# Kernel optimization log

Measured on AMD Instinct MI355X. Metric: run time of the kernel, lower is better.

Reference implementation:

```python
"""Two consecutive layers of a conditioned, chunk-causal hybrid encoder trunk.

Each layer has two sub-layers:
  1. a token-mixing sub-layer with three parallel mixers on the same normalised input:
     differential attention, HGRN2 and RWKV-7 time mixing;
  2. a SwiGLU channel mixer.
Every sub-layer uses an adaLN-modulated RMSNorm and a gated residual add, driven by c.

Inputs:
  x         (BATCH, SEQ, D_MODEL) float32
  c         (BATCH, D_MODEL) float32
  positions (BATCH, SEQ) int32
  per-layer parameters, stacked over DEPTH
Output:
  (BATCH, SEQ, D_MODEL)
"""
import math
import jax
import jax.numpy as jnp
from jax import lax
import numpy as np

D_MODEL = 1024
BATCH = 32
SEQ = 2048
DEPTH = 2

CHUNK = 64
Q_BLOCK = 128
ROPE_THETA = 10000.0
NORM_EPS = 1e-6

DA_HEADS = 4
DA_QK_DIM = 64
DA_V_DIM = 2 * DA_QK_DIM
DA_WIDTH = DA_HEADS * DA_V_DIM

HG_HEADS = 4
HG_DIM = 128
HG_WIDTH = HG_HEADS * HG_DIM

RW_HEADS = 8
RW_DIM = 64
RW_WIDTH = RW_HEADS * RW_DIM
RW_DECAY_LORA = 64
RW_A_LORA = 64
RW_V_LORA = 32
RW_GATE_LORA = 128
RW_GN_EPS = 64e-5
RW_COLS = (RW_WIDTH, RW_WIDTH, RW_WIDTH, RW_DECAY_LORA, RW_A_LORA, RW_GATE_LORA)
RW_SHIFT_WIDTH = sum(RW_COLS)
RW_SPLIT_IDX = tuple(np.cumsum(RW_COLS)[:-1].tolist())

N_BRANCHES = 3
FFN_HIDDEN = -(-8 * D_MODEL // (3 * 256)) * 256
ADA_WIDTH = 6 * D_MODEL

COL_SIZES = (
    2 * DA_HEADS * DA_QK_DIM, 2 * DA_HEADS * DA_QK_DIM, DA_WIDTH,
    HG_WIDTH, HG_WIDTH, HG_WIDTH, HG_WIDTH,
    RW_SHIFT_WIDTH,
    N_BRANCHES * D_MODEL,
)
IN_COLS = sum(COL_SIZES)
SPLIT_IDX = tuple(np.cumsum(COL_SIZES)[:-1].tolist())


def rms_norm(x, w, eps=NORM_EPS):
    xf = x.astype(jnp.float32)
    y = xf * lax.rsqrt(jnp.mean(xf * xf, axis=-1, keepdims=True) + eps)
    return (y * w.astype(jnp.float32)).astype(x.dtype)


def rope_tables(positions):
    inv_freq = ROPE_THETA ** (-jnp.arange(0, DA_QK_DIM, 2, dtype=jnp.float32) / DA_QK_DIM)
    ang = positions.astype(jnp.float32)[..., None] * inv_freq
    return jnp.cos(ang), jnp.sin(ang)


def apply_rope(x, cos, sin):
    cos = cos[:, :, None, None, :]
    sin = sin[:, :, None, None, :]
    x1, x2 = jnp.split(x, 2, axis=-1)
    return jnp.concatenate([x1 * cos - x2 * sin, x2 * cos + x1 * sin], axis=-1)


def diff_attention(q, k, v, cos, sin, lam_vecs, subln_w, layer_idx):
    """Differential attention with the block-causal chunk mask.

    Shapes: q, k (B, S, 512); v (B, S, 512). Returns (B, S, DA_WIDTH).
    """
    Bn, Sn = q.shape[0], q.shape[1]
    q = apply_rope(q.reshape(Bn, Sn, DA_HEADS, 2, DA_QK_DIM).astype(jnp.float32), cos, sin) * (DA_QK_DIM ** -0.5)
    k = apply_rope(k.reshape(Bn, Sn, DA_HEADS, 2, DA_QK_DIM).astype(jnp.float32), cos, sin)
    v = v.reshape(Bn, Sn, DA_HEADS, DA_V_DIM).astype(jnp.float32)
    lam_init = 0.8 - 0.6 * math.exp(-0.3 * layer_idx)
    lv = lam_vecs.astype(jnp.float32)
    lam = jnp.exp(jnp.sum(lv[0] * lv[1])) - jnp.exp(jnp.sum(lv[2] * lv[3])) + lam_init
    outs = []
    for blk in range(Sn // Q_BLOCK):
        start = blk * Q_BLOCK
        end = start + Q_BLOCK
        s = jnp.einsum('bqhme,bkhme->bhmqk', q[:, start:end], k[:, :end])
        q_chunk = (start + jnp.arange(Q_BLOCK)) // CHUNK
        k_chunk = jnp.arange(end) // CHUNK
        allowed = k_chunk[None, :] <= q_chunk[:, None]
        p = jax.nn.softmax(jnp.where(allowed, s, -jnp.inf), axis=-1)
        pd = p[:, :, 0] - lam * p[:, :, 1]
        outs.append(jnp.einsum('bhqk,bkhd->bqhd', pd, v[:, :end]))
    o = jnp.concatenate(outs, axis=1)
    o = rms_norm(o, subln_w) * (1.0 - lam_init)
    return o.reshape(Bn, Sn, DA_WIDTH)


def hgrn2(f_pre, i_in, q_in, g_in, lb, norm_w):
    """HGRN2 recurrence in chunkwise form.

    Recurrence: S_t = diag(f_t) S_{t-1} + (1 - f_t) i_t^T, with output o_t = S_t^T q_t.
    Inputs are (B, S, 512). Returns (B, S, HG_WIDTH).
    """
    Bn, Sn = f_pre.shape[0], f_pre.shape[1]
    nc = Sn // CHUNK
    z = f_pre.astype(jnp.float32)
    lb = lb.astype(jnp.float32)
    log_f = jnp.logaddexp(jnp.log(lb), jnp.log1p(-lb) + jax.nn.log_sigmoid(z))
    key = (1.0 - lb) * jax.nn.sigmoid(-z)

    def to_chunks(t):
        return t.astype(jnp.float32).reshape(Bn, nc, CHUNK, HG_HEADS, HG_DIM).transpose(1, 0, 3, 2, 4)

    causal = jnp.tril(jnp.ones((CHUNK, CHUNK), dtype=bool))

    def chunk_step(state, inp):
        qc, kc, vc, lfc = inp
        b = jnp.cumsum(lfc, axis=2)
        rel = jnp.where(causal[:, :, None], b[:, :, :, None, :] - b[:, :, None, :, :], -jnp.inf)
        scores = jnp.einsum('bhqd,bhkd,bhqkd->bhqk', qc, kc, jnp.exp(rel))
        o_intra = jnp.einsum('bhqk,bhkv->bhqv', scores, vc)
        o_inter = jnp.einsum('bhqd,bhdv->bhqv', qc * jnp.exp(b), state)
        b_last = b[:, :, -1:, :]
        new_state = jnp.exp(b_last)[:, :, 0, :, None] * state + jnp.einsum(
            'bhkd,bhkv->bhdv', kc * jnp.exp(b_last - b), vc)
        return new_state, o_intra + o_inter

    s0 = jnp.zeros((Bn, HG_HEADS, HG_DIM, HG_DIM), jnp.float32)
    _, o = lax.scan(chunk_step, s0, (to_chunks(q_in), to_chunks(key), to_chunks(i_in), to_chunks(log_f)))
    o = o.transpose(1, 0, 3, 2, 4).reshape(Bn, Sn, HG_HEADS, HG_DIM)
    g = jax.nn.silu(g_in.astype(jnp.float32)).reshape(Bn, Sn, HG_HEADS, HG_DIM)
    return (rms_norm(o, norm_w) * g).reshape(Bn, Sn, HG_WIDTH)


def rwkv7(u, mu, w0, w2, a0, a2, g2, k_k, k_a, r_k, gn_w, gn_b, v_first, v_res):
    """RWKV-7 time mixing on the branch's slice of the combined projection.

    Input u is (B, S, RW_SHIFT_WIDTH). Returns the branch output (B, S, RW_WIDTH) and v_first.
    """
    Bn, Sn = u.shape[0], u.shape[1]
    u = u.astype(jnp.float32)
    u_prev = jnp.pad(u, ((0, 0), (1, 0), (0, 0)))[:, :-1]
    u = u + (u_prev - u) * mu
    r, k, v, w_lo, a_lo, g_lo = jnp.split(u, RW_SPLIT_IDX, axis=-1)
    w = -jax.nn.softplus(-(w0 + jnp.tanh(w_lo) @ w2)) - 0.5
    decay = jnp.exp(-jnp.exp(w))
    a = jax.nn.sigmoid(a0 + a_lo @ a2)
    g = jax.nn.sigmoid(g_lo) @ g2
    if v_res is None:
        v_first = v
    else:
        v0, v1, v2 = v_res
        v = v + (v_first - v) * jax.nn.sigmoid(v0 + (v @ v1) @ v2)

    def heads(t):
        return t.reshape(Bn, Sn, RW_HEADS, RW_DIM)

    kk = heads(k * k_k)
    kk = kk * lax.rsqrt(jnp.maximum(jnp.sum(kk * kk, axis=-1, keepdims=True), 1e-24))
    k = k * (1.0 + (a - 1.0) * k_a)
    r_h, k_h, v_h, w_h, a_h = heads(r), heads(k), heads(v), heads(decay), heads(a)

    def step(state, inp):
        r_t, w_t, k_t, v_t, kk_t, a_t = inp
        sa = jnp.einsum('bhvk,bhk->bhv', state, -kk_t)
        state = (state * w_t[:, :, None, :] + sa[..., None] * (kk_t * a_t)[:, :, None, :]
                 + v_t[..., None] * k_t[:, :, None, :])
        return state, jnp.einsum('bhvk,bhk->bhv', state, r_t)

    s0 = jnp.zeros((Bn, RW_HEADS, RW_DIM, RW_DIM), jnp.float32)
    xs = tuple(t.transpose(1, 0, 2, 3) for t in (r_h, w_h, k_h, v_h, kk, a_h))
    _, o = lax.scan(step, s0, xs)
    o = o.transpose(1, 0, 2, 3)
    mean = jnp.mean(o, axis=-1, keepdims=True)
    var = jnp.mean(jnp.square(o - mean), axis=-1, keepdims=True)
    o = (o - mean) * lax.rsqrt(var + RW_GN_EPS) * gn_w.reshape(RW_HEADS, RW_DIM) + gn_b.reshape(RW_HEADS, RW_DIM)
    o = o + jnp.sum(r_h * k_h * r_k, axis=-1, keepdims=True) * v_h
    return o.reshape(Bn, Sn, RW_WIDTH) * g, v_first


def setup_inputs(seed: int = 0) -> dict:
    key = jax.random.key(seed)
    keys = jax.random.split(key, 40)
    counter = [0]

    def nk():
        counter[0] += 1
        return keys[counter[0] - 1]

    def normal(shape, scale):
        return jax.random.normal(nk(), shape, jnp.float32) * scale

    L, D = DEPTH, D_MODEL
    x = normal((BATCH, SEQ, D), 1.0)
    c = normal((BATCH, D), 1.0)
    offset = jax.random.randint(nk(), (BATCH, 1), 0, 1024, dtype=jnp.int32)
    positions = offset + jnp.arange(SEQ, dtype=jnp.int32)[None, :]
    return {
        "x": x,
        "c": c,
        "positions": positions,
        "ada_w": normal((L, D, ADA_WIDTH), 0.5 * D ** -0.5),
        "ada_b": normal((L, ADA_WIDTH), 0.01),
        "norm_mix_w": 1.0 + normal((L, D), 0.05),
        "norm_ffn_w": 1.0 + normal((L, D), 0.05),
        "w_in": normal((L, D, IN_COLS), D ** -0.5),
        "da_lambda": normal((L, 4, DA_QK_DIM), 0.1),
        "da_subln_w": 1.0 + normal((L, DA_V_DIM), 0.05),
        "hg_lb": normal((L, HG_WIDTH), 0.5),
        "hg_norm_w": 1.0 + normal((L, HG_DIM), 0.05),
        "rw_mu": jax.random.uniform(nk(), (L, RW_SHIFT_WIDTH), jnp.float32, 0.0, 1.0),
        "rw_w0": jax.random.uniform(nk(), (L, RW_WIDTH), jnp.float32, -6.0, -1.0),
        "rw_w2": normal((L, RW_DECAY_LORA, RW_WIDTH), RW_DECAY_LORA ** -0.5),
        "rw_a0": normal((L, RW_WIDTH), 0.1),
        "rw_a2": normal((L, RW_A_LORA, RW_WIDTH), RW_A_LORA ** -0.5),
        "rw_g2": normal((L, RW_GATE_LORA, RW_WIDTH), RW_GATE_LORA ** -0.5),
        "rw_k_k": 0.85 + normal((L, RW_WIDTH), 0.05),
        "rw_k_a": 1.0 + normal((L, RW_WIDTH), 0.05),
        "rw_r_k": normal((L, RW_HEADS, RW_DIM), 0.1),
        "rw_gn_w": 1.0 + normal((L, RW_WIDTH), 0.05),
        "rw_gn_b": normal((L, RW_WIDTH), 0.01),
        "rw_v0": normal((L - 1, RW_WIDTH), 0.1),
        "rw_v1": normal((L - 1, RW_WIDTH, RW_V_LORA), RW_WIDTH ** -0.5),
        "rw_v2": normal((L - 1, RW_V_LORA, RW_WIDTH), RW_V_LORA ** -0.5),
        "w_branch_a": normal((L, DA_WIDTH, D), DA_WIDTH ** -0.5),
        "w_branch_b": normal((L, HG_WIDTH, D), HG_WIDTH ** -0.5),
        "w_branch_c": normal((L, RW_WIDTH, D), RW_WIDTH ** -0.5),
        "w_out": normal((L, D, D), D ** -0.5),
        "ffn_w_in": normal((L, D, 2 * FFN_HIDDEN), D ** -0.5),
        "ffn_w_out": normal((L, FFN_HIDDEN, D), FFN_HIDDEN ** -0.5),
        "final_norm_w": 1.0 + normal((D,), 0.05),
    }


def reference(x, c, positions, ada_w, ada_b, norm_mix_w, norm_ffn_w, w_in, da_lambda, da_subln_w,
              hg_lb, hg_norm_w, rw_mu, rw_w0, rw_w2, rw_a0, rw_a2, rw_g2, rw_k_k, rw_k_a, rw_r_k,
              rw_gn_w, rw_gn_b, rw_v0, rw_v1, rw_v2, w_branch_a, w_branch_b, w_branch_c, w_out,
              ffn_w_in, ffn_w_out, final_norm_w):
    dt = x.dtype
    cos, sin = rope_tables(positions)
    lb_all = jnp.cumsum(jax.nn.softmax(hg_lb.astype(jnp.float32), axis=0), axis=0)
    lb_all = lb_all - lb_all[0]
    c_act = jax.nn.silu(c.astype(jnp.float32))
    v_first = None
    for l in range(DEPTH):
        ada = c_act @ ada_w[l].astype(jnp.float32) + ada_b[l].astype(jnp.float32)
        shift1, scale1, gate1, shift2, scale2, gate2 = [t[:, None, :] for t in jnp.split(ada, 6, axis=-1)]

        h = rms_norm(x, norm_mix_w[l]).astype(jnp.float32) * (1.0 + scale1) + shift1
        u = h.astype(dt) @ w_in[l]
        da_q, da_k, da_v, hg_f, hg_i, hg_q, hg_g, rw_u, gates = jnp.split(u, SPLIT_IDX, axis=-1)
        o_a = diff_attention(da_q, da_k, da_v, cos, sin, da_lambda[l], da_subln_w[l], l)
        o_b = hgrn2(hg_f, hg_i, hg_q, hg_g, lb_all[l], hg_norm_w[l])
        v_res = None if l == 0 else (rw_v0[l - 1], rw_v1[l - 1], rw_v2[l - 1])
        o_c, v_first = rwkv7(rw_u, rw_mu[l], rw_w0[l], rw_w2[l], rw_a0[l], rw_a2[l], rw_g2[l],
                             rw_k_k[l], rw_k_a[l], rw_r_k[l], rw_gn_w[l], rw_gn_b[l], v_first, v_res)
        g_a, g_b, g_c = jnp.split(jax.nn.sigmoid(gates.astype(jnp.float32)), N_BRANCHES, axis=-1)
        merged = g_a * (o_a @ w_branch_a[l]) + g_b * (o_b @ w_branch_b[l]) + g_c * (o_c @ w_branch_c[l])
        mix = merged.astype(dt) @ w_out[l]
        x = x + (gate1 * mix).astype(dt)

        h = rms_norm(x, norm_ffn_w[l]).astype(jnp.float32) * (1.0 + scale2) + shift2
        gate_h, up_h = jnp.split(h.astype(dt) @ ffn_w_in[l], 2, axis=-1)
        ffn = (jax.nn.silu(gate_h) * up_h) @ ffn_w_out[l]
        x = x + (gate2 * ffn).astype(dt)
    return rms_norm(x, final_norm_w)
```

## Files before the change

### kernel.hip

```cpp
#include <hip/hip_runtime.h>
#include <hip/hip_cooperative_groups.h>
#include <stdint.h>
#include <cstdio>
namespace cg = cooperative_groups;

typedef unsigned short bf16_t;
typedef short bf16x8 __attribute__((ext_vector_type(8)));
typedef float f32x4 __attribute__((ext_vector_type(4)));
typedef float f32x2 __attribute__((ext_vector_type(2)));
#define DEV __device__ __forceinline__
#define PHASE __device__ __forceinline__

#ifndef SINGLE_LAUNCH
#define SINGLE_LAUNCH 1
#endif

constexpr int T_TOK = 65536, DM = 1024, SEQ = 2048, US = 4864, ADAW = 6144, FFH = 2816;
constexpr size_t WIN = 0, WBA = 8650752, WBB = 9175040, WBC = 9699328, WOUT = 10223616, WFI = 11272192,
                 WFO = 17039360, WLAYER = 19922944;
constexpr int SMEM_BYTES = 80896;
constexpr int NPHASE = 20;

struct Params {
  const float* x; const float* c; const int* pos;
  const float *ada_w, *ada_b, *norm_mix_w, *norm_ffn_w, *w_in, *da_lambda, *da_subln_w, *hg_lb, *hg_norm_w;
  const float *rw_mu, *rw_w0, *rw_w2, *rw_a0, *rw_a2, *rw_g2, *rw_k_k, *rw_k_a, *rw_r_k, *rw_gn_w, *rw_gn_b;
  const float *rw_v0, *rw_v1, *rw_v2, *w_br_a, *w_br_b, *w_br_c, *w_out, *ffn_w_in, *ffn_w_out, *final_norm_w;
  float* out;
  bf16_t* wt; float* ada; bf16_t* h; bf16_t* u; bf16_t* vT; bf16_t* vfirst; float* vlo; unsigned* counters;
};

DEV unsigned short f2bf(float f) { unsigned u = __float_as_uint(f); u += 0x7FFFu + ((u >> 16) & 1u); return (unsigned short)(u >> 16); }
DEV float bf2f(unsigned short h) { return __uint_as_float(((unsigned)h) << 16); }
DEV unsigned pack2(float a, float b) { return (unsigned)f2bf(a) | ((unsigned)f2bf(b) << 16); }
DEV float sigm(float x) { return 1.f / (1.f + __expf(-x)); }
DEV float lo16(unsigned v) { return __uint_as_float(v << 16); }
DEV float hi16(unsigned v) { return __uint_as_float(v & 0xFFFF0000u); }
#define UNPACK8(v, f) { f[0]=lo16(v.x); f[1]=hi16(v.x); f[2]=lo16(v.y); f[3]=hi16(v.y); f[4]=lo16(v.z); f[5]=hi16(v.z); f[6]=lo16(v.w); f[7]=hi16(v.w); }
#define PACK8(f) make_uint4(pack2(f[0],f[1]), pack2(f[2],f[3]), pack2(f[4],f[5]), pack2(f[6],f[7]))
template <int CTRL> DEV float dpp(float x) { return __int_as_float(__builtin_amdgcn_update_dpp(0, __float_as_int(x), CTRL, 0xF, 0xF, true)); }
DEV float red8_sum(float x) { x += dpp<0xB1>(x); x += dpp<0x4E>(x); x += dpp<0x141>(x); return x; }
DEV float red16_sum(float x) { x = red8_sum(x); x += dpp<0x140>(x); return x; }
DEV float red16_max(float x) { x = fmaxf(x, dpp<0xB1>(x)); x = fmaxf(x, dpp<0x4E>(x)); x = fmaxf(x, dpp<0x141>(x)); x = fmaxf(x, dpp<0x140>(x)); return x; }
DEV float wave_sum(float x) {
#pragma unroll
  for (int o = 32; o >= 1; o >>= 1) x += __shfl_xor(x, o, 64);
  return x;
}
DEV int opaque_tid() { int t = threadIdx.x; asm volatile("" : "+v"(t)); return t; }
DEV bf16x8 as_frag(uint4 v) { union { uint4 u; bf16x8 b; } c; c.u = v; return c.b; }
#define MFMA(a, b, c) __builtin_amdgcn_mfma_f32_16x16x32_bf16(a, b, c, 0, 0, 0)

template <int NT>
DEV void gemm_tile(const int tid, const bf16_t* A, int lda, const bf16_t* B, int ldb, int K, char* smem,
                   f32x4 (&acc)[4][NT]) {
  constexpr int BN = NT * 32;
  constexpr int LS = 64;
  bf16_t* As = (bf16_t*)smem;
  bf16_t* Bs = As + 2 * 128 * LS;
  const int lane = tid & 63, wave = tid >> 6, wr = wave >> 1, wc = wave & 1;
  const int fr = lane & 15, fq = lane >> 4;
  constexpr int NB = BN * 8 / 256;
#pragma unroll
  for (int m = 0; m < 4; ++m)
#pragma unroll
    for (int n = 0; n < NT; ++n) acc[m][n] = (f32x4){0.f, 0.f, 0.f, 0.f};
  const int nk = K >> 6;
  const int lrow = tid >> 3, lcc = tid & 7;
  const bf16_t* Ap = A + (size_t)lrow * lda + ((lcc ^ (lrow & 7)) * 8);
  const bf16_t* Bp = B + (size_t)lrow * ldb + ((lcc ^ (lrow & 7)) * 8);
  const size_t a32 = (size_t)32 * lda, b32 = (size_t)32 * ldb;
  const int rofs0 = (fq ^ (fr & 7)) * 8, rofs1 = rofs0 ^ 32;
#define GT_DMA(buf, koff)                                                                                    \
  {                                                                                                          \
    bf16_t* Ad = As + (buf) * 128 * LS + tid * 8;                                                            \
    bf16_t* Bd = Bs + (buf) * BN * LS + tid * 8;                                                             \
    _Pragma("unroll") for (int i = 0; i < 4; ++i)                                                            \
      __builtin_amdgcn_global_load_lds((const unsigned*)(Ap + i * a32 + (koff)), (unsigned*)(Ad + i * 32 * LS), 16, 0, 0); \
    _Pragma("unroll") for (int i = 0; i < NB; ++i)                                                           \
      __builtin_amdgcn_global_load_lds((const unsigned*)(Bp + i * b32 + (koff)), (unsigned*)(Bd + i * 32 * LS), 16, 0, 0); \
  }
  GT_DMA(0, 0)
  asm volatile("s_waitcnt vmcnt(0)" ::: "memory");
  __syncthreads();
  for (int kt = 0; kt < nk; ++kt) {
    const int buf = kt & 1;
    if (kt + 1 < nk) GT_DMA(buf ^ 1, (kt + 1) * 64)
    const bf16_t* Ab = As + buf * 128 * LS + (wr * 64 + fr) * LS;
    const bf16_t* Bb = Bs + buf * BN * LS + (wc * (NT * 16) + fr) * LS;
#pragma unroll
    for (int ks = 0; ks < 2; ++ks) {
      const int ro = ks ? rofs1 : rofs0;
      bf16x8 af[4], bfr[NT];
#pragma unroll
      for (int m = 0; m < 4; ++m) af[m] = *(const bf16x8*)(Ab + m * 16 * LS + ro);
#pragma unroll
      for (int n = 0; n < NT; ++n) bfr[n] = *(const bf16x8*)(Bb + n * 16 * LS + ro);
#pragma unroll
      for (int m = 0; m < 4; ++m)
#pragma unroll
        for (int n = 0; n < NT; ++n) acc[m][n] = MFMA(af[m], bfr[n], acc[m][n]);
    }
    asm volatile("s_waitcnt vmcnt(0)" ::: "memory");
    __syncthreads();
  }
#undef GT_DMA
}

template <int NT>
DEV void stage_acc(const int tid, float* Cs, const f32x4 (&acc)[4][NT]) {
  constexpr int LDC = NT * 32 + 4;
  const int lane = tid & 63, wave = tid >> 6, wr = wave >> 1, wc = wave & 1, fr = lane & 15, fq = lane >> 4;
#pragma unroll
  for (int m = 0; m < 4; ++m)
#pragma unroll
    for (int n = 0; n < NT; ++n)
#pragma unroll
      for (int j = 0; j < 4; ++j) Cs[(wr * 64 + m * 16 + fq * 4 + j) * LDC + wc * (NT * 16) + n * 16 + fr] = acc[m][n][j];
}

DEV void gemm_tile256(const int tid, const bf16_t* A, int lda, const bf16_t* B, int ldb, int K, char* smem,
                      f32x4 (&acc)[8][4]) {
  bf16_t* As = (bf16_t*)smem;
  bf16_t* Bs = As + 3 * 8192;
  const int lane = tid & 63, wave = tid >> 6, wr = wave >> 1, wc = wave & 1;
  const int fr = lane & 15, fq = lane >> 4;
#pragma unroll
  for (int m = 0; m < 8; ++m)
#pragma unroll
    for (int n = 0; n < 4; ++n) acc[m][n] = (f32x4){0.f, 0.f, 0.f, 0.f};
  const int nk = K >> 5;
  const int drow = tid >> 2, dphys = tid & 3, dg = (0 - (tid >> 4)) & 3;
  const bf16_t* Ap = A + (size_t)drow * lda + ((dphys ^ dg) * 8);
  const bf16_t* Bp = B + (size_t)drow * ldb + ((dphys ^ dg) * 8);
  const size_t a64 = (size_t)64 * lda, b64 = (size_t)64 * ldb;
  const int rofs = (fq ^ ((0 - (fr >> 2)) & 3)) * 8;
#define G2_DMA(st, kk)                                                                                        \
  {                                                                                                           \
    bf16_t* Ad = As + (st) * 8192 + tid * 8;                                                                  \
    bf16_t* Bd = Bs + (st) * 4096 + tid * 8;                                                                  \
    _Pragma("unroll") for (int i = 0; i < 4; ++i)                                                             \
      __builtin_amdgcn_global_load_lds((const unsigned*)(Ap + i * a64 + (kk) * 32), (unsigned*)(Ad + i * 2048), 16, 0, 0); \
    _Pragma("unroll") for (int i = 0; i < 2; ++i)                                                             \
      __builtin_amdgcn_global_load_lds((const unsigned*)(Bp + i * b64 + (kk) * 32), (unsigned*)(Bd + i * 2048), 16, 0, 0); \
  }
  G2_DMA(0, 0)
  G2_DMA(1, 1)
  int st = 0;
  for (int kt = 0; kt < nk; ++kt) {
    if (kt + 1 < nk) asm volatile("s_waitcnt vmcnt(6)" ::: "memory");
    else asm volatile("s_waitcnt vmcnt(0)" ::: "memory");
    __builtin_amdgcn_s_barrier();
    asm volatile("" ::: "memory");
    const int s2 = (st >= 1) ? st - 1 : 2;
    const bool pf = (kt + 2 < nk);
    bf16_t* Ad = As + s2 * 8192 + tid * 8;
    bf16_t* Bd = Bs + s2 * 4096 + tid * 8;
    const bf16_t* Asrc = Ap + (kt + 2) * 32;
    const bf16_t* Bsrc = Bp + (kt + 2) * 32;
    const bf16_t* Ab = As + st * 8192 + (wr * 128 + fr) * 32 + rofs;
    const bf16_t* Bb = Bs + st * 4096 + (wc * 64 + fr) * 32 + rofs;
    bf16x8 bfr[4], af[4];
#pragma unroll
    for (int n = 0; n < 4; ++n) bfr[n] = *(const bf16x8*)(Bb + n * 512);
#pragma unroll
    for (int m = 0; m < 4; ++m) af[m] = *(const bf16x8*)(Ab + m * 512);
#pragma unroll
    for (int m = 0; m < 8; ++m) {
#pragma unroll
      for (int n = 0; n < 4; ++n) acc[m][n] = MFMA(af[m & 3], bfr[n], acc[m][n]);
      if (m + 4 < 8) af[m & 3] = *(const bf16x8*)(Ab + (m + 4) * 512);
      if (pf) {
        if (m < 4) __builtin_amdgcn_global_load_lds((const unsigned*)(Asrc + m * a64), (unsigned*)(Ad + m * 2048), 16, 0, 0);
        else if (m < 6) __builtin_amdgcn_global_load_lds((const unsigned*)(Bsrc + (m - 4) * b64), (unsigned*)(Bd + (m - 4) * 2048), 16, 0, 0);
      }
      __builtin_amdgcn_sched_barrier(0);
    }
    st = (st == 2) ? 0 : st + 1;
  }
#undef G2_DMA
  __syncthreads();
}

template <int PS>
DEV void stage_half(const int tid, float* Cs, const f32x4 (&acc)[8][4]) {
  const int lane = tid & 63, wave = tid >> 6, wr = wave >> 1, wc = wave & 1, fr = lane & 15, fq = lane >> 4;
#pragma unroll
  for (int m = 0; m < 4; ++m)
#pragma unroll
    for (int n = 0; n < 4; ++n)
#pragma unroll
      for (int j = 0; j < 4; ++j) Cs[(wr * 64 + m * 16 + fq * 4 + j) * 132 + wc * 64 + n * 16 + fr] = acc[PS * 4 + m][n][j];
}
#define RMAP(r, ps) ((((r) >> 6) << 7) + (ps) * 64 + ((r) & 63))

DEV bool tile_for(int it, int nM, int nN, int& tm, int& tn) {
  const int nx = gridDim.x >> 3;
  const int xcd = blockIdx.x & 7, local = blockIdx.x >> 3;
  const long id = ((long)it * 8 + xcd) * nx + local;
  if (local >= nx || id >= (long)nM * nN) return false;
  const int per_group = 8 * nN;
  const int g = (int)(id / per_group), r = (int)(id % per_group);
  tn = r >> 3; tm = g * 8 + (r & 7);
  return true;
}

PHASE void phase_prep(const Params& p, char* smem) {
  const int tid = opaque_tid();
  if (blockIdx.x == 0 && tid < 8) p.counters[tid] = 0u;
  if (blockIdx.x == 0) for (int i = tid; i < 3456; i += 256) p.counters[256 + i] = 0u;
  float* tile = (float*)smem;
  const int NCONV = 2 * 4864, NADA = 192;
  for (int item0 = blockIdx.x; item0 < NCONV + NADA; item0 += gridDim.x) {
    const int item = (item0 < NADA) ? (NCONV + item0) : (item0 - NADA);
    if (item < NCONV) {
      const int l = item / 4864; int r = item % 4864;
      const float* src; int K, Nsrc, nT, perm = 0; size_t dst;
      if (r < 2112) { src = p.w_in + (size_t)l * 1024 * 8448; K = 1024; Nsrc = 8448; dst = WIN; nT = 132; }
      else if (r < 2240) { r -= 2112; src = p.w_br_a + (size_t)l * 512 * 1024; K = 512; Nsrc = 1024; dst = WBA; nT = 16; }
      else if (r < 2368) { r -= 2240; src = p.w_br_b + (size_t)l * 512 * 1024; K = 512; Nsrc = 1024; dst = WBB; nT = 16; }
      else if (r < 2496) { r -= 2368; src = p.w_br_c + (size_t)l * 512 * 1024; K = 512; Nsrc = 1024; dst = WBC; nT = 16; }
      else if (r < 2752) { r -= 2496; src = p.w_out + (size_t)l * 1024 * 1024; K = 1024; Nsrc = 1024; dst = WOUT; nT = 16; }
      else if (r < 4160) { r -= 2752; src = p.ffn_w_in + (size_t)l * 1024 * 5632; K = 1024; Nsrc = 5632; dst = WFI; nT = 88; perm = 1; }
      else { r -= 4160; src = p.ffn_w_out + (size_t)l * 2816 * 1024; K = 2816; Nsrc = 1024; dst = WFO; nT = 16; }
      const int kt = r / nT, nt = r % nT;
      const int colbase = perm ? ((nt & 1) * FFH + 64 * (nt >> 1)) : nt * 64;
      __syncthreads();
#pragma unroll
      for (int i = 0; i < 16; ++i) {
        const int k = i * 4 + (tid >> 6), j = tid & 63;
        tile[k * 65 + j] = src[(size_t)(kt * 64 + k) * Nsrc + colbase + j];
      }
      __syncthreads();
      const int row = tid >> 2, kc = (tid & 3) * 16;
      float f[16];
#pragma unroll
      for (int i = 0; i < 16; ++i) f[i] = tile[(kc + i) * 65 + row];
      bf16_t* d = p.wt + (size_t)l * WLAYER + dst + (size_t)(nt * 64 + row) * K + kt * 64 + kc;
      *(uint4*)d = make_uint4(pack2(f[0], f[1]), pack2(f[2], f[3]), pack2(f[4], f[5]), pack2(f[6], f[7]));
      *(uint4*)(d + 8) = make_uint4(pack2(f[8], f[9]), pack2(f[10], f[11]), pack2(f[12], f[13]), pack2(f[14], f[15]));
    } else {
      const int a = item - NCONV;
      const int l = a / 96, r = a % 96, ntile = r >> 2, bg = r & 3;
      float* cact = (float*)smem;
      __syncthreads();
      for (int i = tid; i < 8 * 1024; i += 256) {
        const float cv = p.c[(size_t)(bg * 8 + (i >> 10)) * DM + (i & 1023)];
        cact[i] = cv * sigm(cv);
      }
      __syncthreads();
      const int n = ntile * 256 + tid;
      const float* W = p.ada_w + (size_t)l * DM * ADAW + n;
      float acc[8];
#pragma unroll
      for (int b = 0; b < 8; ++b) acc[b] = 0.f;
      for (int k0 = 0; k0 < DM; k0 += 16) {
        float w[16];
#pragma unroll
        for (int kk = 0; kk < 16; ++kk) w[kk] = W[(size_t)(k0 + kk) * ADAW];
#pragma unroll
        for (int kk = 0; kk < 16; ++kk)
#pragma unroll
          for (int b = 0; b < 8; ++b) acc[b] += cact[b * 1024 + k0 + kk] * w[kk];
      }
      const float bias = p.ada_b[l * ADAW + n];
#pragma unroll
      for (int b = 0; b < 8; ++b) p.ada[((size_t)l * 32 + bg * 8 + b) * ADAW + n] = acc[b] + bias;
    }
  }
}

PHASE void phase_norm(const float* __restrict__ x, const float* __restrict__ w, const float* __restrict__ ada_l,
                    int shift_off, int scale_off, bf16_t* __restrict__ h) {
  const int tid = opaque_tid();
  const int lane = tid & 63, wave = tid >> 6;
  for (int row = blockIdx.x * 4 + wave; row < T_TOK; row += gridDim.x * 4) {
    const float* xr = x + (size_t)row * DM;
    float4 v[4]; float ss = 0.f;
#pragma unroll
    for (int i = 0; i < 4; ++i) { v[i] = *(const float4*)(xr + i * 256 + lane * 4); ss += v[i].x * v[i].x + v[i].y * v[i].y + v[i].z * v[i].z + v[i].w * v[i].w; }
    ss = wave_sum(ss);
    const float rstd = rsqrtf(ss * (1.f / DM) + 1e-6f);
    const float* ad = ada_l + (size_t)(row / SEQ) * ADAW;
#pragma unroll
    for (int i = 0; i < 4; ++i) {
      const int col = i * 256 + lane * 4;
      const float4 ww = *(const float4*)(w + col), sc = *(const float4*)(ad + scale_off + col), sh = *(const float4*)(ad + shift_off + col);
      const float o0 = v[i].x * rstd * ww.x * (1.f + sc.x) + sh.x, o1 = v[i].y * rstd * ww.y * (1.f + sc.y) + sh.y;
      const float o2 = v[i].z * rstd * ww.z * (1.f + sc.z) + sh.z, o3 = v[i].w * rstd * ww.w * (1.f + sc.w) + sh.w;
      *(uint2*)(h + (size_t)row * DM + col) = make_uint2(pack2(o0, o1), pack2(o2, o3));
    }
  }
}

PHASE void phase_final(float* __restrict__ x, const float* __restrict__ w) {
  const int tid = opaque_tid();
  const int lane = tid & 63, wave = tid >> 6;
  for (int row = blockIdx.x * 4 + wave; row < T_TOK; row += gridDim.x * 4) {
    float* xr = x + (size_t)row * DM;
    float4 v[4]; float ss = 0.f;
#pragma unroll
    for (int i = 0; i < 4; ++i) { v[i] = *(const float4*)(xr + i * 256 + lane * 4); ss += v[i].x * v[i].x + v[i].y * v[i].y + v[i].z * v[i].z + v[i].w * v[i].w; }
    ss = wave_sum(ss);
    const float rstd = rsqrtf(ss * (1.f / DM) + 1e-6f);
#pragma unroll
    for (int i = 0; i < 4; ++i) {
      const int col = i * 256 + lane * 4;
      const float4 ww = *(const float4*)(w + col);
      *(float4*)(xr + col) = make_float4(v[i].x * rstd * ww.x, v[i].y * rstd * ww.y, v[i].z * rstd * ww.z, v[i].w * rstd * ww.w);
    }
  }
}

PHASE void phase_gemm_in(const Params& p, int l, char* smem) {
  const bf16_t* Wt = p.wt + (size_t)l * WLAYER + WIN;
  float* Cs = (float*)smem;
  const int tid = opaque_tid();
  for (int it = 0;; ++it) {
    int tm, tn;
    if (!tile_for(it, 256, 42, tm, tn)) break;
    f32x4 acc[8][4];
    gemm_tile256(tid, p.h + (size_t)tm * 256 * DM, DM, Wt + (size_t)tn * 128 * DM, DM, DM, smem, acc);
    const size_t row0 = (size_t)tm * 256;
#pragma unroll
    for (int ps = 0; ps < 2; ++ps) {
      if (ps == 0) stage_half<0>(tid, Cs, acc); else stage_half<1>(tid, Cs, acc);
      __syncthreads();
      if (tn < 8) {
        const float qs = (tn < 4) ? 0.125f : 1.f;
        const int ch = tid & 15, g = ch >> 3, cc = ch & 7;
        if (cc < 4) {
#pragma unroll 1
          for (int i = 0; i < 8; ++i) {
            const int r = (tid >> 4) + i * 16;
            const size_t grow = row0 + RMAP(r, ps);
            const float pos = (float)p.pos[grow];
            const float* c1 = Cs + r * 132 + g * 64 + cc * 8;
            float o1[8], o2[8];
#pragma unroll
            for (int e = 0; e < 8; ++e) {
              const float x1 = c1[e], x2 = c1[32 + e];
              const float inv = exp2f(-(float)(cc * 8 + e) * 0.41524101186092029f);
              float rev = pos * inv * 0.15915494309189535f;
              rev -= rintf(rev);
              const float sn = __builtin_amdgcn_sinf(rev), cs = __builtin_amdgcn_cosf(rev);
              o1[e] = (x1 * cs - x2 * sn) * qs; o2[e] = (x2 * cs + x1 * sn) * qs;
            }
            bf16_t* d = p.u + grow * US + tn * 128 + g * 64 + cc * 8;
            *(uint4*)d = PACK8(o1);
            *(uint4*)(d + 32) = PACK8(o2);
          }
        }
      } else if (tn < 12) {
        const int b = (int)(row0 / SEQ), s0 = (int)(row0 % SEQ), vc0 = (tn - 8) * 128;
        const int rch = tid & 15;
#pragma unroll 1
        for (int i = 0; i < 8; ++i) {
          const int c = (tid >> 4) + i * 16;
          float f[8];
#pragma unroll
          for (int j = 0; j < 8; ++j) f[j] = Cs[(rch * 8 + j) * 132 + c];
          *(uint4*)(p.vT + ((size_t)b * 512 + vc0 + c) * SEQ + s0 + RMAP(rch * 8, ps)) = PACK8(f);
        }
      } else {
        const int ch = tid & 15;
#pragma unroll 1
        for (int i = 0; i < 8; ++i) {
          const int r = (tid >> 4) + i * 16;
          const float4 a = *(const float4*)(Cs + r * 132 + ch * 8), b = *(const float4*)(Cs + r * 132 + ch * 8 + 4);
          *(uint4*)(p.u + (row0 + RMAP(r, ps)) * US + tn * 128 - 512 + ch * 8) = make_uint4(pack2(a.x, a.y), pack2(a.z, a.w), pack2(b.x, b.y), pack2(b.z, b.w));
        }
      }
      __syncthreads();
    }
  }
}

PHASE void phase_vlo(const Params& p, int l, char* smem) {
  float* vs = (float*)smem;
  const int tid = opaque_tid();
  const float* mu = p.rw_mu + (size_t)l * 1792 + 1024;
  const float* v1 = p.rw_v1;
  for (int item = blockIdx.x; item < T_TOK / 32; item += gridDim.x) {
    const size_t tok0 = (size_t)item * 32;
    __syncthreads();
#pragma unroll 1
    for (int i = 0; i < 8; ++i) {
      const int c = tid + i * 256;
      const int t = c >> 6, cc = c & 63;
      const size_t tok = tok0 + t;
      const uint4 cur = *(const uint4*)(p.u + tok * US + 3072 + 1024 + cc * 8);
      uint4 prv = make_uint4(0, 0, 0, 0);
      if ((tok % SEQ) != 0) prv = *(const uint4*)(p.u + (tok - 1) * US + 3072 + 1024 + cc * 8);
      float a[8], b[8];
      UNPACK8(cur, a); UNPACK8(prv, b);
#pragma unroll
      for (int e = 0; e < 8; ++e) vs[t * 512 + cc * 8 + e] = a[e] + (b[e] - a[e]) * mu[cc * 8 + e];
    }
    __syncthreads();
    const int j = tid & 31, tg = tid >> 5;
    float acc[4] = {0.f, 0.f, 0.f, 0.f};
    for (int k0 = 0; k0 < 512; k0 += 16) {
      float w[16];
#pragma unroll
      for (int kk = 0; kk < 16; ++kk) w[kk] = v1[(k0 + kk) * 32 + j];
#pragma unroll
      for (int kk = 0; kk < 16; ++kk)
#pragma unroll
        for (int i = 0; i < 4; ++i) acc[i] += vs[(tg * 4 + i) * 512 + k0 + kk] * w[kk];
    }
#pragma unroll
    for (int i = 0; i < 4; ++i) p.vlo[(tok0 + tg * 4 + i) * 32 + j] = acc[i];
  }
}

PHASE void att_item(const Params& p, int l, int item, char* smem) {
  const int qc = 31 - (item >> 7);
  const int bh = item & 127, b = bh >> 2, h = bh & 3;
  const int tid = opaque_tid(), lane = tid & 63, wave = tid >> 6, fr = lane & 15, fq = lane >> 4;
  const int m = wave >> 1, rh = wave & 1;
  bf16_t* Ks = (bf16_t*)smem;
  bf16_t* Vt = Ks + 2 * 64 * 64;
  bf16_t* Ps = Vt + 128 * 64;
  float* Ox = (float*)smem;
  const size_t tok0 = (size_t)b * SEQ + (size_t)qc * 64;
  const float* lv = p.da_lambda + (size_t)l * 256;
  float d1 = 0.f, d2 = 0.f;
  for (int i = 0; i < 64; ++i) { d1 += lv[i] * lv[64 + i]; d2 += lv[128 + i] * lv[192 + i]; }
  const float lam_init = 0.8f - 0.6f * __expf(-0.3f * (float)l);
  const float lam = __expf(d1) - __expf(d2) + lam_init;

  bf16x8 qf[2][2];
#pragma unroll
  for (int mt = 0; mt < 2; ++mt)
#pragma unroll
    for (int ks = 0; ks < 2; ++ks)
      qf[mt][ks] = *(const bf16x8*)(p.u + (tok0 + rh * 32 + mt * 16 + fr) * US + h * 128 + m * 64 + ks * 32 + fq * 8);
  f32x4 o[2][8];
  float mx[2][4], ls[2][4];
#pragma unroll
  for (int mt = 0; mt < 2; ++mt) {
#pragma unroll
    for (int n = 0; n < 8; ++n) o[mt][n] = (f32x4){0.f, 0.f, 0.f, 0.f};
#pragma unroll
    for (int j = 0; j < 4; ++j) { mx[mt][j] = -1e30f; ls[mt][j] = 0.f; }
  }
  bf16_t* Pw = Ps + wave * 32 * 72;
  const int drow = tid >> 3, dlog = ((tid & 7) ^ ((tid >> 3) & 7)) * 8;
  const bf16_t* Kg = p.u + ((size_t)b * SEQ + (drow & 63)) * US + 512 + h * 128 + dlog;
  const bf16_t* Vg = p.vT + ((size_t)b * 512 + h * 128 + drow) * SEQ + dlog;
  const int rsw = fr & 7;
#define ATT_DMA_K(kt_)                                                                                              \
  _Pragma("unroll") for (int i = 0; i < 4; ++i)                                                                     \
    __builtin_amdgcn_global_load_lds((const unsigned*)(Kg + ((size_t)(kt_) * 64 + (i & 1) * 32) * US + (i >> 1) * 64), \
                                     (unsigned*)(Ks + tid * 8 + i * 2048), 16, 0, 0);
#define ATT_DMA_V(kt_)                                                                                              \
  _Pragma("unroll") for (int i = 0; i < 4; ++i)                                                                     \
    __builtin_amdgcn_global_load_lds((const unsigned*)(Vg + (size_t)(i * 32) * SEQ + (kt_) * 64),                  \
                                     (unsigned*)(Vt + tid * 8 + i * 2048), 16, 0, 0);
  __syncthreads();
  ATT_DMA_K(0)
  for (int kt = 0; kt <= qc; ++kt) {
    asm volatile("s_waitcnt vmcnt(0)" ::: "memory");
    __syncthreads();
    ATT_DMA_V(kt)
    f32x4 s[2][4];
#pragma unroll
    for (int mt = 0; mt < 2; ++mt)
#pragma unroll
      for (int n = 0; n < 4; ++n) s[mt][n] = (f32x4){0.f, 0.f, 0.f, 0.f};
#pragma unroll
    for (int ks = 0; ks < 2; ++ks)
#pragma unroll
      for (int n = 0; n < 4; ++n) {
        const bf16x8 kf = *(const bf16x8*)(Ks + (m * 64 + n * 16 + fr) * 64 + (((ks * 4 + fq) ^ rsw) * 8));
#pragma unroll
        for (int mt = 0; mt < 2; ++mt) s[mt][n] = MFMA(qf[mt][ks], kf, s[mt][n]);
      }
#pragma unroll
    for (int mt = 0; mt < 2; ++mt)
#pragma unroll
      for (int j = 0; j < 4; ++j) {
        float tmax = fmaxf(fmaxf(s[mt][0][j], s[mt][1][j]), fmaxf(s[mt][2][j], s[mt][3][j]));
        tmax = red16_max(tmax);
        const float mnew = fmaxf(mx[mt][j], tmax);
        const float alpha = __expf(mx[mt][j] - mnew);
        float rs = 0.f;
#pragma unroll
        for (int n = 0; n < 4; ++n) {
          const float pv = __expf(s[mt][n][j] - mnew);
          rs += pv;
          Pw[(mt * 16 + fq * 4 + j) * 72 + n * 16 + fr] = f2bf(pv);
        }
        rs = red16_sum(rs);
        ls[mt][j] = ls[mt][j] * alpha + rs;
        mx[mt][j] = mnew;
#pragma unroll
        for (int n = 0; n < 8; ++n) o[mt][n][j] *= alpha;
      }
    asm volatile("s_waitcnt vmcnt(0)" ::: "memory");
    __syncthreads();
    if (kt < qc) { ATT_DMA_K(kt + 1) }
#pragma unroll
    for (int ks = 0; ks < 2; ++ks) {
      bf16x8 pf[2];
#pragma unroll
      for (int mt = 0; mt < 2; ++mt) pf[mt] = *(const bf16x8*)(Pw + (mt * 16 + fr) * 72 + ks * 32 + fq * 8);
#pragma unroll
      for (int n = 0; n < 8; ++n) {
        const bf16x8 vf = *(const bf16x8*)(Vt + (n * 16 + fr) * 64 + (((ks * 4 + fq) ^ rsw) * 8));
#pragma unroll
        for (int mt = 0; mt < 2; ++mt) o[mt][n] = MFMA(pf[mt], vf, o[mt][n]);
      }
    }
  }
#undef ATT_DMA_K
#undef ATT_DMA_V
  __syncthreads();
#pragma unroll
  for (int mt = 0; mt < 2; ++mt)
#pragma unroll
    for (int j = 0; j < 4; ++j) {
      const float inv = 1.f / ls[mt][j];
#pragma unroll
      for (int n = 0; n < 8; ++n) o[mt][n][j] *= inv;
    }
  if (m == 1) {
#pragma unroll
    for (int mt = 0; mt < 2; ++mt)
#pragma unroll
      for (int n = 0; n < 8; ++n)
#pragma unroll
        for (int j = 0; j < 4; ++j) Ox[(rh * 32 + mt * 16 + fq * 4 + j) * 132 + n * 16 + fr] = o[mt][n][j];
  }
  __syncthreads();
  if (m == 0) {
    const float* sw = p.da_subln_w + (size_t)l * 128;
    float wv[8];
#pragma unroll
    for (int n = 0; n < 8; ++n) wv[n] = sw[n * 16 + fr] * (1.f - lam_init);
#pragma unroll
    for (int mt = 0; mt < 2; ++mt)
#pragma unroll
      for (int j = 0; j < 4; ++j) {
        float ss = 0.f;
        float d[8];
#pragma unroll
        for (int n = 0; n < 8; ++n) {
          d[n] = o[mt][n][j] - lam * Ox[(rh * 32 + mt * 16 + fq * 4 + j) * 132 + n * 16 + fr];
          ss += d[n] * d[n];
        }
        ss = red16_sum(ss);
        const float rstd = rsqrtf(ss * (1.f / 128.f) + 1e-6f);
        bf16_t* dst = p.u + (tok0 + rh * 32 + mt * 16 + fq * 4 + j) * US + h * 128 + fr;
#pragma unroll
        for (int n = 0; n < 8; ++n) dst[n * 16] = f2bf(d[n] * rstd * wv[n]);
      }
  }
  __syncthreads();
}

PHASE void hgrn_item(const Params& p, int l, int item, char* smem) {
  const int b = item >> 2, h = item & 3;
  const int tid = opaque_tid(), lane = tid & 63, wave = tid >> 6, fr = lane & 15, fq = lane >> 4;
  bf16_t* Qs = (bf16_t*)smem;
  bf16_t* Kn = Qs + 32 * 136;
  bf16_t* KT = Kn + 32 * 136;
  bf16_t* VT = KT + 128 * 40;
  bf16_t* Ps = VT + 128 * 40;
  bf16_t* ST = Ps + 32 * 40;
  float* lfb = (float*)ST;
  float* red = (float*)(ST + 128 * 136);
  float* blast = red + 64;
  const int t_ = tid >> 3, d0 = (tid & 7) * 16;
  float lbv[16];
#pragma unroll
  for (int i = 0; i < 16; ++i) {
    const int c = h * 128 + d0 + i;
    lbv[i] = (l == 0) ? 0.f : sigm(p.hg_lb[512 + c] - p.hg_lb[c]);
  }
  f32x4 S[2][8];
#pragma unroll
  for (int mm = 0; mm < 2; ++mm)
#pragma unroll
    for (int n = 0; n < 8; ++n) S[mm][n] = (f32x4){0.f, 0.f, 0.f, 0.f};
  const float* nw = p.hg_norm_w + (size_t)l * 128;

  for (int ch = 0; ch < 64; ++ch) {
    const size_t tok0 = (size_t)b * SEQ + (size_t)ch * 32;
    __syncthreads();
    float qv[16], kv[16];
    {
      const bf16_t* base = p.u + (tok0 + t_) * US + h * 128 + d0;
      float zv[16], iv[16];
      { const uint4 a = *(const uint4*)(base + 1024), c = *(const uint4*)(base + 1024 + 8); float* z0 = zv; float* z1 = zv + 8; UNPACK8(a, z0); UNPACK8(c, z1); }
      { const uint4 a = *(const uint4*)(base + 1536), c = *(const uint4*)(base + 1536 + 8); float* z0 = iv; float* z1 = iv + 8; UNPACK8(a, z0); UNPACK8(c, z1); }
      { const uint4 a = *(const uint4*)(base + 2048), c = *(const uint4*)(base + 2048 + 8); float* z0 = qv; float* z1 = qv + 8; UNPACK8(a, z0); UNPACK8(c, z1); }
#pragma unroll
      for (int i = 0; i < 16; ++i) {
        const float z = zv[i], lb = lbv[i];
        const float ez = __expf(-fabsf(z));
        float lf;
        if (lb > 0.f) {
          const float sg = (z >= 0.f) ? 1.f / (1.f + ez) : ez / (1.f + ez);
          lf = __logf(lb + (1.f - lb) * sg);
        } else {
          lf = -(fmaxf(-z, 0.f) + __logf(1.f + ez));
        }
        const float sgn = (z >= 0.f) ? ez / (1.f + ez) : 1.f / (1.f + ez);
        kv[i] = (1.f - lb) * sgn;
        lfb[t_ * 128 + d0 + i] = lf;
        VT[(d0 + i) * 40 + t_] = f2bf(iv[i]);
      }
    }
    __syncthreads();
    if (tid < 128) {
      float v[32];
#pragma unroll
      for (int t = 0; t < 32; ++t) v[t] = lfb[t * 128 + tid];
      float bsum = 0.f;
#pragma unroll
      for (int t = 0; t < 32; ++t) { bsum += v[t]; lfb[t * 128 + tid] = bsum; }
      blast[tid] = bsum;
    }
    __syncthreads();
    {
      float qo[16], ko[16];
#pragma unroll
      for (int i = 0; i < 16; ++i) {
        const float bb = lfb[t_ * 128 + d0 + i];
        qo[i] = qv[i] * __expf(bb);
        ko[i] = kv[i] * __expf(fminf(-bb, 80.f));
        KT[(d0 + i) * 40 + t_] = f2bf(ko[i]);
      }
      float* q0 = qo; float* q1 = qo + 8; float* k0 = ko; float* k1 = ko + 8;
      *(uint4*)(Qs + t_ * 136 + d0) = PACK8(q0);
      *(uint4*)(Qs + t_ * 136 + d0 + 8) = PACK8(q1);
      *(uint4*)(Kn + t_ * 136 + d0) = PACK8(k0);
      *(uint4*)(Kn + t_ * 136 + d0 + 8) = PACK8(k1);
    }
    __syncthreads();
#pragma unroll
    for (int mm = 0; mm < 2; ++mm)
#pragma unroll
      for (int n = 0; n < 8; ++n)
        *(uint2*)(ST + (n * 16 + fr) * 136 + wave * 32 + mm * 16 + fq * 4) =
            make_uint2(pack2(S[mm][n][0], S[mm][n][1]), pack2(S[mm][n][2], S[mm][n][3]));
    {
      const int mt = wave >> 1, nt = wave & 1;
      f32x4 sc = (f32x4){0.f, 0.f, 0.f, 0.f};
#pragma unroll
      for (int ks = 0; ks < 4; ++ks) {
        const bf16x8 a = *(const bf16x8*)(Qs + (mt * 16 + fr) * 136 + ks * 32 + fq * 8);
        const bf16x8 bb = *(const bf16x8*)(Kn + (nt * 16 + fr) * 136 + ks * 32 + fq * 8);
        sc = MFMA(a, bb, sc);
      }
#pragma unroll
      for (int j = 0; j < 4; ++j) {
        const int t = mt * 16 + fq * 4 + j, key = nt * 16 + fr;
        Ps[t * 40 + key] = f2bf(key <= t ? sc[j] : 0.f);
      }
    }
    __syncthreads();
    {
      const int mt = wave & 1, nb = (wave >> 1) * 4;
      f32x4 oo[4];
#pragma unroll
      for (int n = 0; n < 4; ++n) oo[n] = (f32x4){0.f, 0.f, 0.f, 0.f};
      {
        const bf16x8 a = *(const bf16x8*)(Ps + (mt * 16 + fr) * 40 + fq * 8);
#pragma unroll
        for (int n = 0; n < 4; ++n) {
          const bf16x8 bb = *(const bf16x8*)(VT + ((nb + n) * 16 + fr) * 40 + fq * 8);
          oo[n] = MFMA(a, bb, oo[n]);
        }
      }
#pragma unroll
      for (int ks = 0; ks < 4; ++ks) {
        const bf16x8 a = *(const bf16x8*)(Qs + (mt * 16 + fr) * 136 + ks * 32 + fq * 8);
#pragma unroll
        for (int n = 0; n < 4; ++n) {
          const bf16x8 bb = *(const bf16x8*)(ST + ((nb + n) * 16 + fr) * 136 + ks * 32 + fq * 8);
          oo[n] = MFMA(a, bb, oo[n]);
        }
      }
#pragma unroll
      for (int j = 0; j < 4; ++j) {
        float ss = 0.f;
#pragma unroll
        for (int n = 0; n < 4; ++n) ss += oo[n][j] * oo[n][j];
        ss = red16_sum(ss);
        if (fr == 0) red[(mt * 16 + fq * 4 + j) * 2 + (wave >> 1)] = ss;
      }
      __syncthreads();
#pragma unroll
      for (int j = 0; j < 4; ++j) {
        const int t = mt * 16 + fq * 4 + j;
        const float rstd = rsqrtf((red[t * 2] + red[t * 2 + 1]) * (1.f / 128.f) + 1e-6f);
        bf16_t* gp = p.u + (tok0 + t) * US + 2560 + h * 128 + nb * 16 + fr;
#pragma unroll
        for (int n = 0; n < 4; ++n) {
          const float g = bf2f(gp[n * 16]);
          gp[n * 16] = f2bf(oo[n][j] * rstd * nw[(nb + n) * 16 + fr] * (g * sigm(g)));
        }
      }
    }
    {
      bf16x8 af[2];
#pragma unroll
      for (int mm = 0; mm < 2; ++mm) af[mm] = *(const bf16x8*)(KT + (wave * 32 + mm * 16 + fr) * 40 + fq * 8);
#pragma unroll
      for (int n = 0; n < 8; ++n) {
        const bf16x8 bb = *(const bf16x8*)(VT + (n * 16 + fr) * 40 + fq * 8);
#pragma unroll
        for (int mm = 0; mm < 2; ++mm) S[mm][n] = MFMA(af[mm], bb, S[mm][n]);
      }
#pragma unroll
      for (int mm = 0; mm < 2; ++mm)
#pragma unroll
        for (int j = 0; j < 4; ++j) {
          const float e = __expf(blast[wave * 32 + mm * 16 + fq * 4 + j]);
#pragma unroll
          for (int n = 0; n < 8; ++n) S[mm][n][j] *= e;
        }
    }
  }
  __syncthreads();
}

DEV uint4 rw_act(const uint4 cur, const uint4 prv, const float* mul8, int mode) {
  const float4 m0 = *(const float4*)(mul8), m1 = *(const float4*)(mul8 + 4);
  const float mm[8] = {m0.x, m0.y, m0.z, m0.w, m1.x, m1.y, m1.z, m1.w};
  float a[8], b[8], o[8];
  UNPACK8(cur, a); UNPACK8(prv, b);
#pragma unroll
  for (int e = 0; e < 8; ++e) {
    float v = a[e] + (b[e] - a[e]) * mm[e];
    if (mode == 1) { const float t = __expf(-2.f * fabsf(v)); const float th = (1.f - t) / (1.f + t); v = (v >= 0.f) ? th : -th; }
    else if (mode == 2) v = sigm(v);
    o[e] = v;
  }
  return PACK8(o);
}
DEV bf16x8 rw_bfrag(const float* W, int k0, int col) {
  float o[8];
#pragma unroll
  for (int e = 0; e < 8; ++e) o[e] = W[(size_t)(k0 + e) * 512 + col];
  return as_frag(PACK8(o));
}

PHASE void rwkv_item(const Params& p, int l, int item, char* smem) {
  const int b = item >> 3, h = item & 7;
  const int tid = opaque_tid(), lane = tid & 63, wave = tid >> 6, fr = lane & 15, fq = lane >> 4;
  float* R = (float*)smem;
  float* K = R + 2048; float* KK = K + 2048; float* W = KK + 2048; float* BB = W + 2048;
  float* V = BB + 2048; float* G = V + 2048; float* O = G + 2048;
  float* cst = O + 2048;
  float* mul = cst + 512;
  bf16_t* rawL = (bf16_t*)smem;
  float* vloL = (float*)(smem + 17424);
  const float* mu = p.rw_mu + (size_t)l * 1792;
  const int hc_n = h * 64 + wave * 16 + fr;
  bf16x8 w2f[2], a2f[2], g2f[4], v2f;
#pragma unroll
  for (int ks = 0; ks < 2; ++ks) {
    w2f[ks] = rw_bfrag(p.rw_w2 + (size_t)l * 64 * 512, ks * 32 + fq * 8, hc_n);
    a2f[ks] = rw_bfrag(p.rw_a2 + (size_t)l * 64 * 512, ks * 32 + fq * 8, hc_n);
  }
#pragma unroll
  for (int ks = 0; ks < 4; ++ks) g2f[ks] = rw_bfrag(p.rw_g2 + (size_t)l * 128 * 512, ks * 32 + fq * 8, hc_n);
  v2f = w2f[0];
  if (l > 0) v2f = rw_bfrag(p.rw_v2, fq * 8, hc_n);
  const float w0c = p.rw_w0[l * 512 + hc_n], a0c = p.rw_a0[l * 512 + hc_n];
  const float v0c = (l > 0) ? p.rw_v0[hc_n] : 0.f;
  const int t_ = tid >> 3, n0 = (tid & 7) * 8;
  __syncthreads();
  if (tid < 64) {
    const int hc = h * 64 + tid;
    cst[tid] = p.rw_k_k[l * 512 + hc]; cst[64 + tid] = p.rw_k_a[l * 512 + hc]; cst[128 + tid] = p.rw_r_k[l * 512 + hc];
    cst[192 + tid] = p.rw_gn_w[l * 512 + hc]; cst[256 + tid] = p.rw_gn_b[l * 512 + hc];
    cst[320 + tid] = mu[hc]; cst[384 + tid] = mu[512 + hc]; cst[448 + tid] = mu[1024 + hc];
  }
  mul[tid] = mu[1536 + tid];
  const float* kkc = cst + n0; const float* kac = cst + 64 + n0; const float* rkc = cst + 128 + n0;
  const float* gnw = cst + 192 + n0; const float* gnb = cst + 256 + n0;
  const float* mur = cst + 320 + n0; const float* muk = cst + 384 + n0; const float* muv = cst + 448 + n0;
  const int kq = lane & 7, row0 = wave * 16 + (lane >> 3), row1 = row0 + 8;
  f32x2 S0p[4], S1p[4];
#pragma unroll
  for (int e = 0; e < 4; ++e) { S0p[e] = (f32x2){0.f, 0.f}; S1p[e] = (f32x2){0.f, 0.f}; }

  uint4 pl0, pl1, pl2, pl3, pl4, pcr, pck, pcv, ppr, ppk, ppv, pvf;
  float4 pvl;
#define RW_PREFETCH(ch_)                                                                                    \
  {                                                                                                         \
    const size_t tk0 = (size_t)b * SEQ + (size_t)(ch_) * 32;                                                 \
    const bf16_t* lb_ = p.u + (tk0 - 1) * US + 3072 + 1536 + (tid & 31) * 8;                                 \
    const int r0_ = tid >> 5;                                                                               \
    pl0 = make_uint4(0, 0, 0, 0); if (!((ch_) == 0 && r0_ == 0)) pl0 = *(const uint4*)(lb_ + (size_t)r0_ * US); \
    pl1 = *(const uint4*)(lb_ + (size_t)(r0_ + 8) * US);                                                     \
    pl2 = *(const uint4*)(lb_ + (size_t)(r0_ + 16) * US);                                                    \
    pl3 = *(const uint4*)(lb_ + (size_t)(r0_ + 24) * US);                                                    \
    pl4 = make_uint4(0, 0, 0, 0); if (tid < 32) pl4 = *(const uint4*)(lb_ + (size_t)32 * US);                \
    const bf16_t* cu_ = p.u + (tk0 + t_) * US + 3072 + h * 64 + n0;                                          \
    pcr = *(const uint4*)cu_; pck = *(const uint4*)(cu_ + 512); pcv = *(const uint4*)(cu_ + 1024);           \
    if ((ch_) == 0 && t_ == 0) { ppr = make_uint4(0, 0, 0, 0); ppk = ppr; ppv = ppr; }                        \
    else { ppr = *(const uint4*)(cu_ - US); ppk = *(const uint4*)(cu_ - US + 512); ppv = *(const uint4*)(cu_ - US + 1024); } \
    if (l > 0) {                                                                                            \
      pvl = *(const float4*)(p.vlo + (tk0 + (tid >> 3)) * 32 + (tid & 7) * 4);                               \
      pvf = *(const uint4*)(p.vfirst + (tk0 + t_) * 512 + h * 64 + n0);                                      \
    } else { pvl = make_float4(0.f, 0.f, 0.f, 0.f); pvf = make_uint4(0, 0, 0, 0); }                          \
  }
  RW_PREFETCH(0)

  for (int ch = 0; ch < 64; ++ch) {
    const size_t tok0 = (size_t)b * SEQ + (size_t)ch * 32;
    __syncthreads();
    {
      const int r0_ = tid >> 5, cc_ = (tid & 31) * 8;
      *(uint4*)(rawL + r0_ * 264 + cc_) = pl0;
      *(uint4*)(rawL + (r0_ + 8) * 264 + cc_) = pl1;
      *(uint4*)(rawL + (r0_ + 16) * 264 + cc_) = pl2;
      *(uint4*)(rawL + (r0_ + 24) * 264 + cc_) = pl3;
      if (tid < 32) *(uint4*)(rawL + 32 * 264 + cc_) = pl4;
      *(float4*)(vloL + (tid >> 3) * 36 + (tid & 7) * 4) = pvl;
    }
    __syncthreads();
    {
      const int cc_ = (tid & 31) * 8, tr = tid >> 5;
      const int mode = (cc_ < 64) ? 1 : ((cc_ < 128) ? 0 : 2);
      uint4 a0, a1, a2, a3;
      a0 = rw_act(*(const uint4*)(rawL + (tr + 1) * 264 + cc_), *(const uint4*)(rawL + tr * 264 + cc_), mul + cc_, mode);
      a1 = rw_act(*(const uint4*)(rawL + (tr + 9) * 264 + cc_), *(const uint4*)(rawL + (tr + 8) * 264 + cc_), mul + cc_, mode);
      a2 = rw_act(*(const uint4*)(rawL + (tr + 17) * 264 + cc_), *(const uint4*)(rawL + (tr + 16) * 264 + cc_), mul + cc_, mode);
      a3 = rw_act(*(const uint4*)(rawL + (tr + 25) * 264 + cc_), *(const uint4*)(rawL + (tr + 24) * 264 + cc_), mul + cc_, mode);
      __syncthreads();
      *(uint4*)(rawL + tr * 264 + cc_) = a0;
      *(uint4*)(rawL + (tr + 8) * 264 + cc_) = a1;
      *(uint4*)(rawL + (tr + 16) * 264 + cc_) = a2;
      *(uint4*)(rawL + (tr + 24) * 264 + cc_) = a3;
    }
    __syncthreads();
#pragma unroll 1
    for (int mt = 0; mt < 2; ++mt) {
      const int row = mt * 16 + fr;
      const bf16_t* ar = rawL + row * 264 + fq * 8;
      f32x4 aw = (f32x4){0.f, 0.f, 0.f, 0.f}, aa = aw, ag = aw, av = aw;
#pragma unroll
      for (int ks = 0; ks < 2; ++ks) {
        aw = MFMA(*(const bf16x8*)(ar + ks * 32), w2f[ks], aw);
        aa = MFMA(*(const bf16x8*)(ar + 64 + ks * 32), a2f[ks], aa);
      }
#pragma unroll
      for (int ks = 0; ks < 4; ++ks) ag = MFMA(*(const bf16x8*)(ar + 128 + ks * 32), g2f[ks], ag);
      if (l > 0) {
        const float4 x0 = *(const float4*)(vloL + row * 36 + fq * 8), x1 = *(const float4*)(vloL + row * 36 + fq * 8 + 4);
        const uint4 pk = make_uint4(pack2(x0.x, x0.y), pack2(x0.z, x0.w), pack2(x1.x, x1.y), pack2(x1.z, x1.w));
        av = MFMA(as_frag(pk), v2f, av);
      }
#pragma unroll
      for (int j = 0; j < 4; ++j) {
        const int t = mt * 16 + fq * 4 + j, n = wave * 16 + fr;
        const float wv = -(w0c + aw[j]);
        const float sp = fmaxf(wv, 0.f) + __logf(1.f + __expf(-fabsf(wv)));
        const float wl = -sp - 0.5f;
        W[t * 64 + n] = __expf(-__expf(wl));
        BB[t * 64 + n] = sigm(a0c + aa[j]);
        G[t * 64 + n] = ag[j];
        if (l > 0) O[t * 64 + n] = sigm(v0c + av[j]);
      }
    }
    __syncthreads();
    {
      const size_t tok = tok0 + t_;
      float cr[8], ck[8], cv[8], pr[8], pk[8], pv[8];
      UNPACK8(pcr, cr); UNPACK8(pck, ck); UNPACK8(pcv, cv);
      UNPACK8(ppr, pr); UNPACK8(ppk, pk); UNPACK8(ppv, pv);
      float kx[8], kkv[8], vs[8], ss = 0.f;
#pragma unroll
      for (int e = 0; e < 8; ++e) {
        R[t_ * 64 + n0 + e] = cr[e] + (pr[e] - cr[e]) * mur[e];
        kx[e] = ck[e] + (pk[e] - ck[e]) * muk[e];
        vs[e] = cv[e] + (pv[e] - cv[e]) * muv[e];
        kkv[e] = kx[e] * kkc[e]; ss += kkv[e] * kkv[e];
      }
      ss = red8_sum(ss);
      const float rn = rsqrtf(fmaxf(ss, 1e-24f));
#pragma unroll
      for (int e = 0; e < 8; ++e) {
        const float a = BB[t_ * 64 + n0 + e];
        const float kn = kkv[e] * rn;
        K[t_ * 64 + n0 + e] = kx[e] * (1.f + (a - 1.f) * kac[e]);
        KK[t_ * 64 + n0 + e] = kn;
        BB[t_ * 64 + n0 + e] = kn * a;
      }
      if (l == 0) {
        *(uint4*)(p.vfirst + tok * 512 + h * 64 + n0) = PACK8(vs);
      } else {
        float vf[8]; UNPACK8(pvf, vf);
#pragma unroll
        for (int e = 0; e < 8; ++e) vs[e] = vs[e] + (vf[e] - vs[e]) * O[t_ * 64 + n0 + e];
      }
#pragma unroll
      for (int e = 0; e < 8; ++e) V[t_ * 64 + n0 + e] = vs[e];
    }
    __syncthreads();
    if (ch + 1 < 64) RW_PREFETCH(ch + 1)
    asm volatile("" ::: "memory");
#pragma unroll 4
    for (int t = 0; t < 32; ++t) {
      const float* base = R + t * 64 + kq * 8;
      const float4 r0 = *(const float4*)(base), r1 = *(const float4*)(base + 4);
      const float4 k0 = *(const float4*)(base + 2048), k1 = *(const float4*)(base + 2048 + 4);
      const float4 q0 = *(const float4*)(base + 4096), q1 = *(const float4*)(base + 4096 + 4);
      const float4 w0 = *(const float4*)(base + 6144), w1 = *(const float4*)(base + 6144 + 4);
      const float4 b0 = *(const float4*)(base + 8192), b1 = *(const float4*)(base + 8192 + 4);
      const float va = V[t * 64 + row0], vb = V[t * 64 + row1];
      const f32x2 rr[4] = {{r0.x, r0.y}, {r0.z, r0.w}, {r1.x, r1.y}, {r1.z, r1.w}};
      const f32x2 ww[4] = {{w0.x, w0.y}, {w0.z, w0.w}, {w1.x, w1.y}, {w1.z, w1.w}};
      const f32x2 kk_[4] = {{k0.x, k0.y}, {k0.z, k0.w}, {k1.x, k1.y}, {k1.z, k1.w}};
      const f32x2 qq[4] = {{q0.x, q0.y}, {q0.z, q0.w}, {q1.x, q1.y}, {q1.z, q1.w}};
      const f32x2 bb[4] = {{b0.x, b0.y}, {b0.z, b0.w}, {b1.x, b1.y}, {b1.z, b1.w}};
      f32x2 a0 = S0p[0] * qq[0], a1 = S1p[0] * qq[0];
#pragma unroll
      for (int e = 1; e < 4; ++e) { a0 += S0p[e] * qq[e]; a1 += S1p[e] * qq[e]; }
      const float sa0 = -red8_sum(a0.x + a0.y), sa1 = -red8_sum(a1.x + a1.y);
      f32x2 sa0v, sa1v, vav, vbv;
      sa0v.x = sa0; sa0v.y = sa0; sa1v.x = sa1; sa1v.y = sa1; vav.x = va; vav.y = va; vbv.x = vb; vbv.y = vb;
      f32x2 o0v = {0.f, 0.f}, o1v = {0.f, 0.f};
#pragma unroll
      for (int e = 0; e < 4; ++e) {
        S0p[e] = S0p[e] * ww[e] + sa0v * bb[e] + vav * kk_[e];
        S1p[e] = S1p[e] * ww[e] + sa1v * bb[e] + vbv * kk_[e];
        o0v += S0p[e] * rr[e]; o1v += S1p[e] * rr[e];
      }
      const float o0 = red8_sum(o0v.x + o0v.y), o1 = red8_sum(o1v.x + o1v.y);
      if (kq == 0) { O[t * 64 + row0] = o0; O[t * 64 + row1] = o1; }
    }
    asm volatile("s_waitcnt vmcnt(0)" ::: "memory");
    __syncthreads();
    {
      const size_t tok = tok0 + t_;
      float ov[8], s1 = 0.f, bon = 0.f;
#pragma unroll
      for (int e = 0; e < 8; ++e) {
        ov[e] = O[t_ * 64 + n0 + e]; s1 += ov[e];
        bon += R[t_ * 64 + n0 + e] * K[t_ * 64 + n0 + e] * rkc[e];
      }
      s1 = red8_sum(s1); bon = red8_sum(bon);
      const float mean = s1 * (1.f / 64.f);
      float s2 = 0.f;
#pragma unroll
      for (int e = 0; e < 8; ++e) { const float d = ov[e] - mean; s2 += d * d; }
      s2 = red8_sum(s2);
      const float rstd = rsqrtf(s2 * (1.f / 64.f) + 64e-5f);
      float y[8];
#pragma unroll
      for (int e = 0; e < 8; ++e)
        y[e] = ((ov[e] - mean) * rstd * gnw[e] + gnb[e] + bon * V[t_ * 64 + n0 + e]) * G[t_ * 64 + n0 + e];
      *(uint4*)(p.u + tok * US + 3072 + h * 64 + n0) = PACK8(y);
    }
  }
#undef RW_PREFETCH
  __syncthreads();
}

PHASE void phase_mix(const Params& p, int l, char* smem) {
  int* sitem = (int*)(smem + SMEM_BYTES - 16);
  const int tid0 = opaque_tid();
  while (true) {
    __syncthreads();
    if (tid0 == 0) *sitem = (int)atomicAdd(p.counters + l * 4 + 0, 1u);
    __syncthreads();
    const int item = *sitem;
    if (item >= 256) break;
    rwkv_item(p, l, item, smem);
  }
  while (true) {
    __syncthreads();
    if (tid0 == 0) *sitem = (int)atomicAdd(p.counters + l * 4 + 1, 1u);
    __syncthreads();
    const int item = *sitem;
    if (item >= 128) break;
    hgrn_item(p, l, item, smem);
  }
  while (true) {
    __syncthreads();
    if (tid0 == 0) *sitem = (int)atomicAdd(p.counters + l * 4 + 2, 1u);
    __syncthreads();
    const int item = *sitem;
    if (item >= 4096) break;
    att_item(p, l, item, smem);
  }
}

DEV void gemm_gates(const int tid, const bf16_t* A, const bf16_t* Wg, int tn, char* smem, unsigned (&Gp)[4][6][2]) {
  bf16_t* As = (bf16_t*)smem;
  bf16_t* Bs = As + 3 * 4096;
  const int lane = tid & 63, wave = tid >> 6, wr = wave >> 1, wc = wave & 1;
  const int fr = lane & 15, fq = lane >> 4;
  f32x4 acc[4][6];
#pragma unroll
  for (int m = 0; m < 4; ++m)
#pragma unroll
    for (int n = 0; n < 6; ++n) acc[m][n] = (f32x4){0.f, 0.f, 0.f, 0.f};
  const int nk = DM >> 5;
  const int drow = tid >> 2, dphys = tid & 3, dg = (0 - (tid >> 4)) & 3;
  const int cofs = (dphys ^ dg) * 8;
  const bf16_t* Ap = A + (size_t)drow * DM + cofs;
  const bf16_t* Bp0; const bf16_t* Bp1; const bf16_t* Bp2;
  {
    int r = drow;
    int wcb = r / 96, br = (r % 96) >> 5, c = r & 31;
    c = (r % 96) & 31;
    Bp0 = Wg + (size_t)(5376 + br * 1024 + tn * 64 + wcb * 32 + c) * DM + cofs;
    r = drow + 64; wcb = r / 96; br = (r % 96) >> 5; c = (r % 96) & 31;
    Bp1 = Wg + (size_t)(5376 + br * 1024 + tn * 64 + wcb * 32 + c) * DM + cofs;
    r = drow + 128; wcb = r / 96; br = (r % 96) >> 5; c = (r % 96) & 31;
    Bp2 = Wg + (size_t)(5376 + br * 1024 + tn * 64 + wcb * 32 + c) * DM + cofs;
  }
  const int rofs = (fq ^ ((0 - (fr >> 2)) & 3)) * 8;
#define GG_DMA(st, kk)                                                                                       \
  {                                                                                                          \
    __builtin_amdgcn_global_load_lds((const unsigned*)(Ap + (kk) * 32), (unsigned*)(As + (st) * 4096 + tid * 8), 16, 0, 0);                     \
    __builtin_amdgcn_global_load_lds((const unsigned*)(Ap + (size_t)64 * DM + (kk) * 32), (unsigned*)(As + (st) * 4096 + tid * 8 + 2048), 16, 0, 0); \
    __builtin_amdgcn_global_load_lds((const unsigned*)(Bp0 + (kk) * 32), (unsigned*)(Bs + (st) * 6144 + tid * 8), 16, 0, 0);                    \
    __builtin_amdgcn_global_load_lds((const unsigned*)(Bp1 + (kk) * 32), (unsigned*)(Bs + (st) * 6144 + tid * 8 + 2048), 16, 0, 0);             \
    __builtin_amdgcn_global_load_lds((const unsigned*)(Bp2 + (kk) * 32), (unsigned*)(Bs + (st) * 6144 + tid * 8 + 4096), 16, 0, 0);             \
  }
  GG_DMA(0, 0)
  GG_DMA(1, 1)
  int st = 0;
  for (int kt = 0; kt < nk; ++kt) {
    if (kt + 1 < nk) asm volatile("s_waitcnt vmcnt(5)" ::: "memory");
    else asm volatile("s_waitcnt vmcnt(0)" ::: "memory");
    __builtin_amdgcn_s_barrier();
    asm volatile("" ::: "memory");
    const int s2 = (st >= 1) ? st - 1 : 2;
    const bf16_t* Ab = As + st * 4096 + (wr * 64 + fr) * 32 + rofs;
    const bf16_t* Bb = Bs + st * 6144 + (wc * 96 + fr) * 32 + rofs;
    bf16x8 bfr[6], af[4];
#pragma unroll
    for (int n = 0; n < 6; ++n) bfr[n] = *(const bf16x8*)(Bb + n * 512);
#pragma unroll
    for (int m = 0; m < 4; ++m) af[m] = *(const bf16x8*)(Ab + m * 512);
    if (kt + 2 < nk) GG_DMA(s2, kt + 2)
#pragma unroll
    for (int m = 0; m < 4; ++m)
#pragma unroll
      for (int n = 0; n < 6; ++n) acc[m][n] = MFMA(af[m], bfr[n], acc[m][n]);
    st = (st == 2) ? 0 : st + 1;
  }
#undef GG_DMA
  __syncthreads();
#pragma unroll
  for (int m = 0; m < 4; ++m)
#pragma unroll
    for (int n = 0; n < 6; ++n) {
      Gp[m][n][0] = pack2(sigm(acc[m][n][0]), sigm(acc[m][n][1]));
      Gp[m][n][1] = pack2(sigm(acc[m][n][2]), sigm(acc[m][n][3]));
    }
}

PHASE void phase_merge(const Params& p, int l, char* smem) {
  const bf16_t* Wl = p.wt + (size_t)l * WLAYER;
  float* Cs = (float*)smem;
  const int tid = opaque_tid();
  for (int it = 0;; ++it) {
    int tm, tn;
    if (!tile_for(it, 512, 16, tm, tn)) break;
    const size_t row0 = (size_t)tm * 128;
    unsigned Gp[4][6][2];
    gemm_gates(tid, p.h + row0 * DM, Wl + WIN, tn, smem, Gp);
    f32x4 acc[4][2], M[4][2];
#pragma unroll
    for (int m = 0; m < 4; ++m)
#pragma unroll
      for (int n = 0; n < 2; ++n) M[m][n] = (f32x4){0.f, 0.f, 0.f, 0.f};
#pragma unroll
    for (int br = 0; br < 3; ++br) {
      const int aoff = (br == 0) ? 0 : (br == 1 ? 2560 : 3072);
      const size_t woff = (br == 0) ? WBA : (br == 1 ? WBB : WBC);
      gemm_tile<2>(tid, p.u + row0 * US + aoff, US, Wl + woff + (size_t)(tn * 64) * 512, 512, 512, smem, acc);
#pragma unroll
      for (int m = 0; m < 4; ++m)
#pragma unroll
        for (int n = 0; n < 2; ++n) {
          M[m][n][0] += lo16(Gp[m][2 * br + n][0]) * acc[m][n][0];
          M[m][n][1] += hi16(Gp[m][2 * br + n][0]) * acc[m][n][1];
          M[m][n][2] += lo16(Gp[m][2 * br + n][1]) * acc[m][n][2];
          M[m][n][3] += hi16(Gp[m][2 * br + n][1]) * acc[m][n][3];
        }
    }
    stage_acc<2>(tid, Cs, M);
    __syncthreads();
    {
      const int ch = tid & 7;
#pragma unroll 1
      for (int i = 0; i < 4; ++i) {
        const int r = (tid >> 3) + i * 32;
        const float4 a = *(const float4*)(Cs + r * 68 + ch * 8), b = *(const float4*)(Cs + r * 68 + ch * 8 + 4);
        *(uint4*)(p.u + (row0 + r) * US + 1024 + tn * 64 + ch * 8) = make_uint4(pack2(a.x, a.y), pack2(a.z, a.w), pack2(b.x, b.y), pack2(b.z, b.w));
      }
    }
    __syncthreads();
  }
}

PHASE void phase_gemm_res(const bf16_t* A, int lda, const bf16_t* Wt, int K, const float* xin, float* xout,
                        const float* ada_l, int gate_off, char* smem) {
  float* Cs = (float*)smem;
  const int tid = opaque_tid();
  for (int it = 0;; ++it) {
    int tm, tn;
    if (!tile_for(it, 256, 8, tm, tn)) break;
    const size_t row0 = (size_t)tm * 256;
    f32x4 acc[8][4];
    gemm_tile256(tid, A + row0 * lda, lda, Wt + (size_t)(tn * 128) * K, K, K, smem, acc);
    const float* gate = ada_l + (size_t)(row0 / SEQ) * ADAW + gate_off + tn * 128;
    const int c4 = (tid & 31) * 4;
    const float4 gv = *(const float4*)(gate + c4);
#pragma unroll
    for (int ps = 0; ps < 2; ++ps) {
      if (ps == 0) stage_half<0>(tid, Cs, acc); else stage_half<1>(tid, Cs, acc);
      __syncthreads();
#pragma unroll 1
      for (int i = 0; i < 16; ++i) {
        const int r = (tid >> 5) + i * 8;
        const float4 cv = *(const float4*)(Cs + r * 132 + c4);
        const size_t off = (row0 + RMAP(r, ps)) * DM + tn * 128 + c4;
        const float4 xv = *(const float4*)(xin + off);
        *(float4*)(xout + off) = make_float4(xv.x + gv.x * cv.x, xv.y + gv.y * cv.y, xv.z + gv.z * cv.z, xv.w + gv.w * cv.w);
      }
      __syncthreads();
    }
  }
}

PHASE void phase_ffn_in(const Params& p, int l, char* smem) {
  const bf16_t* Wt = p.wt + (size_t)l * WLAYER + WFI;
  float* Cs = (float*)smem;
  const int tid = opaque_tid();
  for (int it = 0;; ++it) {
    int tm, tn;
    if (!tile_for(it, 256, 44, tm, tn)) break;
    const size_t row0 = (size_t)tm * 256;
    f32x4 acc[8][4];
    gemm_tile256(tid, p.h + row0 * DM, DM, Wt + (size_t)(tn * 128) * DM, DM, DM, smem, acc);
    const int ch = tid & 7;
#pragma unroll
    for (int ps = 0; ps < 2; ++ps) {
      if (ps == 0) stage_half<0>(tid, Cs, acc); else stage_half<1>(tid, Cs, acc);
      __syncthreads();
#pragma unroll 1
      for (int i = 0; i < 4; ++i) {
        const int r = (tid >> 3) + i * 32;
        const float* cp = Cs + r * 132 + ch * 8;
        float o[8];
#pragma unroll
        for (int e = 0; e < 8; ++e) { const float g = cp[e], uu = cp[64 + e]; o[e] = g * sigm(g) * uu; }
        *(uint4*)(p.u + (row0 + RMAP(r, ps)) * FFH + tn * 64 + ch * 8) = PACK8(o);
      }
      __syncthreads();
    }
  }
}

#define XB_TMO      128
#define XB_XCNT(j)  (256  + 64 * (j))
#define XB_XSUB(j)  (1280 + 64 * (j))
#define XB_XGEN(j)  (2304 + 64 * (j))
#define XB_TOP      3328
#define XB_TOPGEN   3392
#define XCD_BAR_WORDS 3456
#define XB_SPIN_CAP (1u << 18)
#define LAS __attribute__((address_space(3)))
DEV unsigned xb_ld(unsigned* p) { return __hip_atomic_load(p, __ATOMIC_RELAXED, __HIP_MEMORY_SCOPE_AGENT); }
DEV unsigned xb_add(unsigned* p, unsigned v) { return __hip_atomic_fetch_add(p, v, __ATOMIC_RELAXED, __HIP_MEMORY_SCOPE_AGENT); }
DEV unsigned xb_xcc_id() { return (unsigned)__builtin_amdgcn_s_getreg((3 << 11) | 20) & 0xFu; }
#define XB_SPIN(cond, bar) do { unsigned _sp = 0; while (cond) { __builtin_amdgcn_s_sleep(1); \
    if ((++_sp & 255u) == 0u) { if (xb_ld(&(bar)[XB_TMO])) break; if (_sp > XB_SPIN_CAP) { atomicAdd(&(bar)[XB_TMO], 1u); break; } } } } while (0)
struct XcdBarrier { unsigned* bar; unsigned x; volatile LAS unsigned* st; };
DEV XcdBarrier xcd_barrier_post(unsigned* bar, volatile LAS unsigned* st) {
  XcdBarrier b; b.bar = bar; b.x = xb_xcc_id(); b.st = st;
  if (threadIdx.x == 0) (void)xb_add(&bar[XB_XCNT(b.x)], 1u);
  return b;
}
DEV void xcd_barrier_complete(unsigned* bar, unsigned x, unsigned& nloc, unsigned& nx) {
  const unsigned G = gridDim.x * gridDim.y * gridDim.z;
  unsigned sum, cnt, mine, sp = 0u;
  for (;;) {
    sum = 0u; cnt = 0u; mine = 0u;
#pragma unroll
    for (unsigned j = 0; j < 16; ++j) { const unsigned c = xb_ld(&bar[XB_XCNT(j)]); sum += c; cnt += (c > 0u) ? 1u : 0u; mine = (j == x) ? c : mine; }
    if (sum == G) break;
    __builtin_amdgcn_s_sleep(1);
    if ((++sp & 255u) == 0u) { if (xb_ld(&bar[XB_TMO])) break; if (sp > XB_SPIN_CAP) { atomicAdd(&bar[XB_TMO], 1u); break; } }
  }
  nloc = mine > 0u ? mine : 1u; nx = cnt > 0u ? cnt : 1u;
}
DEV void xcd_barrier(const XcdBarrier& b) {
  asm volatile("s_waitcnt vmcnt(0)" ::: "memory");
  __syncthreads();
  if (threadIdx.x == 0) {
    unsigned* bar = b.bar;
    __builtin_amdgcn_s_waitcnt(0);
    unsigned nloc = b.st[0], nx = b.st[1];
    if (nloc == 0u) { xcd_barrier_complete(bar, b.x, nloc, nx); b.st[0] = nloc; b.st[1] = nx; }
    const unsigned old = xb_add(&bar[XB_XSUB(b.x)], 1u);
    const unsigned gen = old / nloc;
    if (old + 1u == (gen + 1u) * nloc) {
      __builtin_amdgcn_fence(__ATOMIC_RELEASE, "agent");
      asm volatile("s_waitcnt vmcnt(0)" ::: "memory");
      const unsigned og = xb_add(&bar[XB_TOP], 1u);
      const unsigned tg = og / nx;
      if (og + 1u == (tg + 1u) * nx) xb_add(&bar[XB_TOPGEN], 1u);
      else XB_SPIN(xb_ld(&bar[XB_TOPGEN]) == tg, bar);
      __builtin_amdgcn_fence(__ATOMIC_ACQUIRE, "agent");
      xb_add(&bar[XB_XGEN(b.x)], 1u);
      asm volatile("s_waitcnt vmcnt(0)" ::: "memory");
    } else {
      XB_SPIN(xb_ld(&bar[XB_XGEN(b.x)]) == gen, bar);
      __builtin_amdgcn_fence(__ATOMIC_ACQUIRE, "agent");
      asm volatile("s_waitcnt vmcnt(0)" ::: "memory");
    }
  }
  __syncthreads();
}

__global__ void __launch_bounds__(256, 2) mega(Params p_in, int ph_lo, int ph_hi) {
  extern __shared__ __attribute__((aligned(16))) char smem[];
  cg::grid_group grid = cg::this_grid();
  const Params& p = p_in;
  bool first = true;
#define RUN(ph) if ((ph) >= ph_lo && (ph) < ph_hi)
  unsigned epoch = 0;
  __shared__ unsigned xb_words[4];
  if (threadIdx.x < 4) xb_words[threadIdx.x] = 0u;
  __syncthreads();
  XcdBarrier xb;
  xb.bar = p.counters + 256; xb.x = 0u; xb.st = (volatile LAS unsigned*)xb_words;
#define SYNC { if (!first) { ++epoch; if (epoch == 1) { grid.sync(); xb = xcd_barrier_post(p.counters + 256, (volatile LAS unsigned*)xb_words); } else xcd_barrier(xb); } first = false; }
  RUN(0) { SYNC; phase_prep(p, smem); }
#pragma unroll 1
  for (int l = 0; l < 2; ++l) {
    const int base = 1 + 9 * l;
    const float* ada_l = p.ada + (size_t)l * 32 * ADAW;
    const bf16_t* Wl = p.wt + (size_t)l * WLAYER;
    const float* xin = (l == 0) ? p.x : p.out;
    RUN(base + 0) { SYNC; phase_norm(xin, p.norm_mix_w + l * DM, ada_l, 0, 1024, p.h); }
    RUN(base + 1) { SYNC; phase_gemm_in(p, l, smem); }
    RUN(base + 2) { if (l > 0) { SYNC; phase_vlo(p, l, smem); } }
    RUN(base + 3) { SYNC; phase_mix(p, l, smem); }
    RUN(base + 4) { SYNC; phase_merge(p, l, smem); }
    RUN(base + 5) { SYNC; phase_gemm_res(p.u + 1024, US, Wl + WOUT, DM, xin, p.out, ada_l, 2048, smem); }
    RUN(base + 6) { SYNC; phase_norm(p.out, p.norm_ffn_w + l * DM, ada_l, 3072, 4096, p.h); }
    RUN(base + 7) { SYNC; phase_ffn_in(p, l, smem); }
    RUN(base + 8) { SYNC; phase_gemm_res(p.u, FFH, Wl + WFO, FFH, p.out, p.out, ada_l, 5120, smem); }
  }
  RUN(NPHASE - 1) { SYNC; phase_final(p.out, p.final_norm_w); }
}

extern "C" void kernel_launch(void* const* d_in, const int* in_sizes, int n_in, void* d_out, int out_size, void* d_ws,
                              size_t ws_size, hipStream_t stream) {
  Params p{};
  p.x = (const float*)d_in[0]; p.c = (const float*)d_in[1]; p.pos = (const int*)d_in[2];
  p.ada_w = (const float*)d_in[3]; p.ada_b = (const float*)d_in[4]; p.norm_mix_w = (const float*)d_in[5];
  p.norm_ffn_w = (const float*)d_in[6]; p.w_in = (const float*)d_in[7]; p.da_lambda = (const float*)d_in[8];
  p.da_subln_w = (const float*)d_in[9]; p.hg_lb = (const float*)d_in[10]; p.hg_norm_w = (const float*)d_in[11];
  p.rw_mu = (const float*)d_in[12]; p.rw_w0 = (const float*)d_in[13]; p.rw_w2 = (const float*)d_in[14];
  p.rw_a0 = (const float*)d_in[15]; p.rw_a2 = (const float*)d_in[16]; p.rw_g2 = (const float*)d_in[17];
  p.rw_k_k = (const float*)d_in[18]; p.rw_k_a = (const float*)d_in[19]; p.rw_r_k = (const float*)d_in[20];
  p.rw_gn_w = (const float*)d_in[21]; p.rw_gn_b = (const float*)d_in[22]; p.rw_v0 = (const float*)d_in[23];
  p.rw_v1 = (const float*)d_in[24]; p.rw_v2 = (const float*)d_in[25]; p.w_br_a = (const float*)d_in[26];
  p.w_br_b = (const float*)d_in[27]; p.w_br_c = (const float*)d_in[28]; p.w_out = (const float*)d_in[29];
  p.ffn_w_in = (const float*)d_in[30]; p.ffn_w_out = (const float*)d_in[31]; p.final_norm_w = (const float*)d_in[32];
  p.out = (float*)d_out;
  char* ws = (char*)d_ws;
  size_t off = 0;
  auto take = [&](size_t bytes) { char* r = ws + off; off += (bytes + 255) & ~(size_t)255; return r; };
  p.counters = (unsigned*)take(16384);
  p.wt = (bf16_t*)take(2 * WLAYER * 2);
  p.ada = (float*)take((size_t)2 * 32 * ADAW * 4);
  p.h = (bf16_t*)take((size_t)T_TOK * DM * 2);
  p.u = (bf16_t*)take((size_t)T_TOK * US * 2);
  p.vT = (bf16_t*)take((size_t)T_TOK * 512 * 2);
  p.vfirst = (bf16_t*)take((size_t)T_TOK * 512 * 2);
  p.vlo = (float*)take((size_t)T_TOK * 32 * 4);
  if (off > ws_size) { fprintf(stderr, "workspace too small: need %zu have %zu\n", off, ws_size); return; }

  static int grid_blocks = 0;
  if (!grid_blocks) {
    hipFuncSetAttribute((const void*)mega, hipFuncAttributeMaxDynamicSharedMemorySize, SMEM_BYTES);
    int dev = 0, cus = 0, per_cu = 0;
    hipGetDevice(&dev);
    hipDeviceGetAttribute(&cus, hipDeviceAttributeMultiprocessorCount, dev);
    hipOccupancyMaxActiveBlocksPerMultiprocessor(&per_cu, mega, 256, SMEM_BYTES);
    if (per_cu > 2) per_cu = 2;
    if (per_cu < 1) per_cu = 1;
    grid_blocks = cus * per_cu;
  }
#if SINGLE_LAUNCH
  int lo = 0, hi = NPHASE;
  void* args[] = {&p, &lo, &hi};
  hipError_t e = hipLaunchCooperativeKernel((void*)mega, dim3(grid_blocks), dim3(256), args, SMEM_BYTES, stream);
  if (e != hipSuccess) fprintf(stderr, "cooperative launch failed: %s (grid %d)\n", hipGetErrorString(e), grid_blocks);
#else
  for (int ph = 0; ph < NPHASE; ++ph) {
    if (ph == 3) continue;
    hipLaunchKernelGGL(mega, dim3(grid_blocks), dim3(256), SMEM_BYTES, stream, p, ph, ph + 1);
  }
#endif
}
```

Measured before the change: 11.22 ms.

## Merge block pairs into 512-thread blocks with 256x256 GEMM tiles

Launches one 512-thread block per CU instead of two 256-thread blocks. Non-GEMM phases treat each half as a virtual block with its own shared-memory slice. The big GEMMs (input projection, output/residual, FFN in/out) now use a new 8-wave kernel that computes 256x256 tiles over the full 2x shared memory, halving the tile count and raising operand reuse per loaded byte. In exchange, block-wide syncs now couple both halves in the mix phase, and register pressure rises under the 512-thread launch bound.

```diff
diff --git a/kernel.hip b/kernel.hip
--- a/kernel.hip
+++ b/kernel.hip
@@ -43,17 +43,23 @@
 DEV float red16_sum(float x) { x = red8_sum(x); x += dpp<0x140>(x); return x; }
 DEV float red16_max(float x) { x = fmaxf(x, dpp<0xB1>(x)); x = fmaxf(x, dpp<0x4E>(x)); x = fmaxf(x, dpp<0x141>(x)); x = fmaxf(x, dpp<0x140>(x)); return x; }
 DEV float wave_sum(float x) {
-#pragma unroll
-  for (int o = 32; o >= 1; o >>= 1) x += __shfl_xor(x, o, 64);
-  return x;
-}
-DEV int opaque_tid() { int t = threadIdx.x; asm volatile("" : "+v"(t)); return t; }
+  x = red16_sum(x);
+  const int xi = __float_as_int(x);
+  return __int_as_float(__builtin_amdgcn_readlane(xi, 0)) + __int_as_float(__builtin_amdgcn_readlane(xi, 16)) +
+         __int_as_float(__builtin_amdgcn_readlane(xi, 32)) + __int_as_float(__builtin_amdgcn_readlane(xi, 48));
+}
+DEV int opaque_tid() { int t = threadIdx.x & 255; asm volatile("" : "+v"(t)); return t; }
+DEV int opaque_tid512() { int t = threadIdx.x; asm volatile("" : "+v"(t)); return t; }
+DEV int vhalf() { return __builtin_amdgcn_readfirstlane((int)(threadIdx.x >> 8)); }
+DEV int vblock() { return (int)blockIdx.x * 2 + vhalf(); }
+DEV int vgrid() { return (int)gridDim.x * 2; }
 DEV bf16x8 as_frag(uint4 v) { union { uint4 u; bf16x8 b; } c; c.u = v; return c.b; }
 #define MFMA(a, b, c) __builtin_amdgcn_mfma_f32_16x16x32_bf16(a, b, c, 0, 0, 0)
 
 template <int NT>
-DEV void gemm_tile(const int tid, const bf16_t* A, int lda, const bf16_t* B, int ldb, int K, char* smem,
+DEV void gemm_tile(const int tid_in, const bf16_t* A, int lda, const bf16_t* B, int ldb, int K, char* smem,
                    f32x4 (&acc)[4][NT]) {
+  int tid = tid_in; asm volatile("" : "+v"(tid));
   constexpr int BN = NT * 32;
   constexpr int LS = 64;
   bf16_t* As = (bf16_t*)smem;
@@ -194,9 +200,81 @@
 }
 #define RMAP(r, ps) ((((r) >> 6) << 7) + (ps) * 64 + ((r) & 63))
 
+DEV void gemm_tile512(const int T, const bf16_t* A, int lda, const bf16_t* B, int ldb, int K, char* smem0,
+                      f32x4 (&acc)[8][4]) {
+  bf16_t* As = (bf16_t*)smem0;
+  bf16_t* Bs = As + 3 * 8192;
+  const int lane = T & 63, wave = T >> 6, wr = wave >> 2, wc = wave & 3;
+  const int fr = lane & 15, fq = lane >> 4;
+#pragma unroll
+  for (int m = 0; m < 8; ++m)
+#pragma unroll
+    for (int n = 0; n < 4; ++n) acc[m][n] = (f32x4){0.f, 0.f, 0.f, 0.f};
+  const int nk = K >> 5;
+  const int drow = T >> 2, dphys = T & 3, dg = (0 - (T >> 4)) & 3;
+  const bf16_t* Ap = A + (size_t)drow * lda + ((dphys ^ dg) * 8);
+  const bf16_t* Bp = B + (size_t)drow * ldb + ((dphys ^ dg) * 8);
+  const size_t a128 = (size_t)128 * lda, b128 = (size_t)128 * ldb;
+  const int rofs = (fq ^ ((0 - (fr >> 2)) & 3)) * 8;
+#pragma unroll
+  for (int ps = 0; ps < 2; ++ps)
+#pragma unroll
+    for (int i = 0; i < 2; ++i) {
+      __builtin_amdgcn_global_load_lds((const unsigned*)(Ap + i * a128 + ps * 32), (unsigned*)(As + ps * 8192 + T * 8 + i * 4096), 16, 0, 0);
+      __builtin_amdgcn_global_load_lds((const unsigned*)(Bp + i * b128 + ps * 32), (unsigned*)(Bs + ps * 8192 + T * 8 + i * 4096), 16, 0, 0);
+    }
+  int st = 0;
+  for (int kt = 0; kt < nk; ++kt) {
+    if (kt + 1 < nk) asm volatile("s_waitcnt vmcnt(4)" ::: "memory");
+    else asm volatile("s_waitcnt vmcnt(0)" ::: "memory");
+    __builtin_amdgcn_s_barrier();
+    asm volatile("" ::: "memory");
+    const int s2 = (st >= 1) ? st - 1 : 2;
+    const bool pf = (kt + 2 < nk);
+    bf16_t* Ad = As + s2 * 8192 + T * 8;
+    bf16_t* Bd = Bs + s2 * 8192 + T * 8;
+    const bf16_t* Asrc = Ap + (kt + 2) * 32;
+    const bf16_t* Bsrc = Bp + (kt + 2) * 32;
+    const bf16_t* Ab = As + st * 8192 + (wr * 128 + fr) * 32 + rofs;
+    const bf16_t* Bb = Bs + st * 8192 + (wc * 64 + fr) * 32 + rofs;
+    bf16x8 bfr[4], af[4];
+#pragma unroll
+    for (int n = 0; n < 4; ++n) bfr[n] = *(const bf16x8*)(Bb + n * 512);
+#pragma unroll
+    for (int m = 0; m < 4; ++m) af[m] = *(const bf16x8*)(Ab + m * 512);
+#pragma unroll
+    for (int m = 0; m < 8; ++m) {
+#pragma unroll
+      for (int n = 0; n < 4; ++n) acc[m][n] = MFMA(af[m & 3], bfr[n], acc[m][n]);
+      if (m + 4 < 8) af[m & 3] = *(const bf16x8*)(Ab + (m + 4) * 512);
+      if (pf) {
+        if (m == 1) __builtin_amdgcn_global_load_lds((const unsigned*)(Asrc), (unsigned*)(Ad), 16, 0, 0);
+        else if (m == 2) __builtin_amdgcn_global_load_lds((const unsigned*)(Asrc + a128), (unsigned*)(Ad + 4096), 16, 0, 0);
+        else if (m == 3) __builtin_amdgcn_global_load_lds((const unsigned*)(Bsrc), (unsigned*)(Bd), 16, 0, 0);
+        else if (m == 4) __builtin_amdgcn_global_load_lds((const unsigned*)(Bsrc + b128), (unsigned*)(Bd + 4096), 16, 0, 0);
+      }
+      __builtin_amdgcn_sched_barrier(0);
+    }
+    st = (st == 2) ? 0 : st + 1;
+  }
+  __syncthreads();
+}
+template <int PS>
+DEV void stage_half512(const int T, float* Cs, const f32x4 (&acc)[8][4]) {
+  const int lane = T & 63, wave = T >> 6, wc = wave & 3, fr = lane & 15, fq = lane >> 4;
+#pragma unroll
+  for (int m = 0; m < 4; ++m)
+#pragma unroll
+    for (int n = 0; n < 4; ++n)
+#pragma unroll
+      for (int j = 0; j < 4; ++j) Cs[((wc >> 1) * 64 + m * 16 + fq * 4 + j) * 132 + (wc & 1) * 64 + n * 16 + fr] = acc[PS * 4 + m][n][j];
+}
+#define GROW(r, ps) (row0 + (size_t)(hf * 128 + (ps) * 64 + ((r) & 63)))
+#define TNC(r) (tn * 2 + ((r) >> 6))
+
 DEV bool tile_for(int it, int nM, int nN, int& tm, int& tn) {
-  const int nx = gridDim.x >> 3;
-  const int xcd = blockIdx.x & 7, local = blockIdx.x >> 3;
+  const int nx = (gridDim.x >> 3) * 2;
+  const int xcd = blockIdx.x & 7, local = (blockIdx.x >> 3) * 2 + vhalf();
   const long id = ((long)it * 8 + xcd) * nx + local;
   if (local >= nx || id >= (long)nM * nN) return false;
   const int per_group = 8 * nN;
@@ -205,13 +283,25 @@
   return true;
 }
 
+DEV bool tile_for_real(int it, int nM, int nN, int& tm, int& tn) {
+  const int nx = (gridDim.x >> 3);
+  const int xcd = blockIdx.x & 7, local = (blockIdx.x >> 3);
+  const long id = ((long)it * 8 + xcd) * nx + local;
+  if (local >= nx || id >= (long)nM * nN) return false;
+  const int per_group = 8 * nN;
+  const int g = (int)(id / per_group), r = (int)(id % per_group);
+  tn = r >> 3; tm = g * 8 + (r & 7);
+  return true;
+}
+
 PHASE void phase_prep(const Params& p, char* smem) {
   const int tid = opaque_tid();
-  if (blockIdx.x == 0 && tid < 8) p.counters[tid] = 0u;
-  if (blockIdx.x == 0) for (int i = tid; i < 3456; i += 256) p.counters[256 + i] = 0u;
+  const int vb = vblock(), vg = vgrid();
+  if (vb == 0 && tid < 8) p.counters[tid] = 0u;
+  if (vb == 0) for (int i = tid; i < 3456; i += 256) p.counters[256 + i] = 0u;
   float* tile = (float*)smem;
   const int NCONV = 2 * 4864, NADA = 192;
-  for (int item0 = blockIdx.x; item0 < NCONV + NADA; item0 += gridDim.x) {
+  for (int item0 = vb; item0 < NCONV + NADA; item0 += vg) {
     const int item = (item0 < NADA) ? (NCONV + item0) : (item0 - NADA);
     if (item < NCONV) {
       const int l = item / 4864; int r = item % 4864;
@@ -274,7 +364,7 @@
                     int shift_off, int scale_off, bf16_t* __restrict__ h) {
   const int tid = opaque_tid();
   const int lane = tid & 63, wave = tid >> 6;
-  for (int row = blockIdx.x * 4 + wave; row < T_TOK; row += gridDim.x * 4) {
+  for (int row = vblock() * 4 + wave; row < T_TOK; row += vgrid() * 4) {
     const float* xr = x + (size_t)row * DM;
     float4 v[4]; float ss = 0.f;
 #pragma unroll
@@ -296,7 +386,7 @@
 PHASE void phase_final(float* __restrict__ x, const float* __restrict__ w) {
   const int tid = opaque_tid();
   const int lane = tid & 63, wave = tid >> 6;
-  for (int row = blockIdx.x * 4 + wave; row < T_TOK; row += gridDim.x * 4) {
+  for (int row = vblock() * 4 + wave; row < T_TOK; row += vgrid() * 4) {
     float* xr = x + (size_t)row * DM;
     float4 v[4]; float ss = 0.f;
 #pragma unroll
@@ -312,28 +402,28 @@
   }
 }
 
-PHASE void phase_gemm_in(const Params& p, int l, char* smem) {
+PHASE void phase_gemm_in(const Params& p, int l, char* smem0) {
   const bf16_t* Wt = p.wt + (size_t)l * WLAYER + WIN;
-  float* Cs = (float*)smem;
-  const int tid = opaque_tid();
+  const int T = opaque_tid512(), tid = T & 255, hf = vhalf();
+  float* Cs = (float*)(smem0 + hf * SMEM_BYTES);
   for (int it = 0;; ++it) {
     int tm, tn;
-    if (!tile_for(it, 256, 42, tm, tn)) break;
+    if (!tile_for_real(it, 256, 21, tm, tn)) break;
     f32x4 acc[8][4];
-    gemm_tile256(tid, p.h + (size_t)tm * 256 * DM, DM, Wt + (size_t)tn * 128 * DM, DM, DM, smem, acc);
+    gemm_tile512(T, p.h + (size_t)tm * 256 * DM, DM, Wt + (size_t)tn * 256 * DM, DM, DM, smem0, acc);
     const size_t row0 = (size_t)tm * 256;
 #pragma unroll
     for (int ps = 0; ps < 2; ++ps) {
-      if (ps == 0) stage_half<0>(tid, Cs, acc); else stage_half<1>(tid, Cs, acc);
+      if (ps == 0) stage_half512<0>(T, Cs, acc); else stage_half512<1>(T, Cs, acc);
       __syncthreads();
-      if (tn < 8) {
-        const float qs = (tn < 4) ? 0.125f : 1.f;
+      if (tn < 4) {
+        const float qs = (tn < 2) ? 0.125f : 1.f;
         const int ch = tid & 15, g = ch >> 3, cc = ch & 7;
         if (cc < 4) {
 #pragma unroll 1
           for (int i = 0; i < 8; ++i) {
             const int r = (tid >> 4) + i * 16;
-            const size_t grow = row0 + RMAP(r, ps);
+            const size_t grow = GROW(r, ps);
             const float pos = (float)p.pos[grow];
             const float* c1 = Cs + r * 132 + g * 64 + cc * 8;
             float o1[8], o2[8];
@@ -346,21 +436,22 @@
               const float sn = __builtin_amdgcn_sinf(rev), cs = __builtin_amdgcn_cosf(rev);
               o1[e] = (x1 * cs - x2 * sn) * qs; o2[e] = (x2 * cs + x1 * sn) * qs;
             }
-            bf16_t* d = p.u + grow * US + tn * 128 + g * 64 + cc * 8;
+            bf16_t* d = p.u + grow * US + TNC(r) * 128 + g * 64 + cc * 8;
             *(uint4*)d = PACK8(o1);
             *(uint4*)(d + 32) = PACK8(o2);
           }
         }
-      } else if (tn < 12) {
-        const int b = (int)(row0 / SEQ), s0 = (int)(row0 % SEQ), vc0 = (tn - 8) * 128;
+      } else if (tn < 6) {
+        const int b = (int)(row0 / SEQ), s0 = (int)(row0 % SEQ);
         const int rch = tid & 15;
+        const int vc0 = (TNC(rch * 8) - 8) * 128;
 #pragma unroll 1
         for (int i = 0; i < 8; ++i) {
           const int c = (tid >> 4) + i * 16;
           float f[8];
 #pragma unroll
           for (int j = 0; j < 8; ++j) f[j] = Cs[(rch * 8 + j) * 132 + c];
-          *(uint4*)(p.vT + ((size_t)b * 512 + vc0 + c) * SEQ + s0 + RMAP(rch * 8, ps)) = PACK8(f);
+          *(uint4*)(p.vT + ((size_t)b * 512 + vc0 + c) * SEQ + s0 + hf * 128 + ps * 64 + ((rch * 8) & 63)) = PACK8(f);
         }
       } else {
         const int ch = tid & 15;
@@ -368,7 +459,7 @@
         for (int i = 0; i < 8; ++i) {
           const int r = (tid >> 4) + i * 16;
           const float4 a = *(const float4*)(Cs + r * 132 + ch * 8), b = *(const float4*)(Cs + r * 132 + ch * 8 + 4);
-          *(uint4*)(p.u + (row0 + RMAP(r, ps)) * US + tn * 128 - 512 + ch * 8) = make_uint4(pack2(a.x, a.y), pack2(a.z, a.w), pack2(b.x, b.y), pack2(b.z, b.w));
+          *(uint4*)(p.u + GROW(r, ps) * US + TNC(r) * 128 - 512 + ch * 8) = make_uint4(pack2(a.x, a.y), pack2(a.z, a.w), pack2(b.x, b.y), pack2(b.z, b.w));
         }
       }
       __syncthreads();
@@ -381,7 +472,7 @@
   const int tid = opaque_tid();
   const float* mu = p.rw_mu + (size_t)l * 1792 + 1024;
   const float* v1 = p.rw_v1;
-  for (int item = blockIdx.x; item < T_TOK / 32; item += gridDim.x) {
+  for (int item = vblock(); item < T_TOK / 32; item += vgrid()) {
     const size_t tok0 = (size_t)item * 32;
     __syncthreads();
 #pragma unroll 1
@@ -966,35 +1057,37 @@
 }
 
 PHASE void phase_mix(const Params& p, int l, char* smem) {
-  int* sitem = (int*)(smem + SMEM_BYTES - 16);
-  const int tid0 = opaque_tid();
+  const int hf = vhalf();
+  int* sitem = (int*)(smem - hf * SMEM_BYTES + SMEM_BYTES - 16);
+  const int t512 = opaque_tid512();
   while (true) {
     __syncthreads();
-    if (tid0 == 0) *sitem = (int)atomicAdd(p.counters + l * 4 + 0, 1u);
-    __syncthreads();
-    const int item = *sitem;
-    if (item >= 256) break;
-    rwkv_item(p, l, item, smem);
+    if (t512 == 0) *sitem = (int)atomicAdd(p.counters + l * 4 + 0, 1u);
+    __syncthreads();
+    const int tk = *sitem;
+    if (tk >= 128) break;
+    rwkv_item(p, l, tk * 2 + hf, smem);
   }
   while (true) {
     __syncthreads();
-    if (tid0 == 0) *sitem = (int)atomicAdd(p.counters + l * 4 + 1, 1u);
-    __syncthreads();
-    const int item = *sitem;
-    if (item >= 128) break;
-    hgrn_item(p, l, item, smem);
+    if (t512 == 0) *sitem = (int)atomicAdd(p.counters + l * 4 + 1, 1u);
+    __syncthreads();
+    const int tk = *sitem;
+    if (tk >= 64) break;
+    hgrn_item(p, l, tk * 2 + hf, smem);
   }
   while (true) {
     __syncthreads();
-    if (tid0 == 0) *sitem = (int)atomicAdd(p.counters + l * 4 + 2, 1u);
-    __syncthreads();
-    const int item = *sitem;
-    if (item >= 4096) break;
-    att_item(p, l, item, smem);
-  }
-}
-
-DEV void gemm_gates(const int tid, const bf16_t* A, const bf16_t* Wg, int tn, char* smem, unsigned (&Gp)[4][6][2]) {
+    if (t512 == 0) *sitem = (int)atomicAdd(p.counters + l * 4 + 2, 1u);
+    __syncthreads();
+    const int tk = *sitem;
+    if (tk >= 2048) break;
+    att_item(p, l, tk * 2 + hf, smem);
+  }
+}
+
+DEV void gemm_gates(const int tid_in, const bf16_t* A, const bf16_t* Wg, int tn, char* smem, unsigned (&Gp)[4][6][2]) {
+  int tid = tid_in; asm volatile("" : "+v"(tid));
   bf16_t* As = (bf16_t*)smem;
   bf16_t* Bs = As + 3 * 4096;
   const int lane = tid & 63, wave = tid >> 6, wr = wave >> 1, wc = wave & 1;
@@ -1007,26 +1100,24 @@
   const int nk = DM >> 5;
   const int drow = tid >> 2, dphys = tid & 3, dg = (0 - (tid >> 4)) & 3;
   const int cofs = (dphys ^ dg) * 8;
-  const bf16_t* Ap = A + (size_t)drow * DM + cofs;
-  const bf16_t* Bp0; const bf16_t* Bp1; const bf16_t* Bp2;
+  const unsigned aofs = (unsigned)(drow * DM + cofs);
+  unsigned bofs0, bofs1, bofs2;
   {
-    int r = drow;
-    int wcb = r / 96, br = (r % 96) >> 5, c = r & 31;
-    c = (r % 96) & 31;
-    Bp0 = Wg + (size_t)(5376 + br * 1024 + tn * 64 + wcb * 32 + c) * DM + cofs;
+    int r = drow; int wcb = r / 96, br = (r % 96) >> 5, c = (r % 96) & 31;
+    bofs0 = (unsigned)((5376 + br * 1024 + tn * 64 + wcb * 32 + c) * DM + cofs);
     r = drow + 64; wcb = r / 96; br = (r % 96) >> 5; c = (r % 96) & 31;
-    Bp1 = Wg + (size_t)(5376 + br * 1024 + tn * 64 + wcb * 32 + c) * DM + cofs;
+    bofs1 = (unsigned)((5376 + br * 1024 + tn * 64 + wcb * 32 + c) * DM + cofs);
     r = drow + 128; wcb = r / 96; br = (r % 96) >> 5; c = (r % 96) & 31;
-    Bp2 = Wg + (size_t)(5376 + br * 1024 + tn * 64 + wcb * 32 + c) * DM + cofs;
+    bofs2 = (unsigned)((5376 + br * 1024 + tn * 64 + wcb * 32 + c) * DM + cofs);
   }
   const int rofs = (fq ^ ((0 - (fr >> 2)) & 3)) * 8;
 #define GG_DMA(st, kk)                                                                                       \
   {                                                                                                          \
-    __builtin_amdgcn_global_load_lds((const unsigned*)(Ap + (kk) * 32), (unsigned*)(As + (st) * 4096 + tid * 8), 16, 0, 0);                     \
-    __builtin_amdgcn_global_load_lds((const unsigned*)(Ap + (size_t)64 * DM + (kk) * 32), (unsigned*)(As + (st) * 4096 + tid * 8 + 2048), 16, 0, 0); \
-    __builtin_amdgcn_global_load_lds((const unsigned*)(Bp0 + (kk) * 32), (unsigned*)(Bs + (st) * 6144 + tid * 8), 16, 0, 0);                    \
-    __builtin_amdgcn_global_load_lds((const unsigned*)(Bp1 + (kk) * 32), (unsigned*)(Bs + (st) * 6144 + tid * 8 + 2048), 16, 0, 0);             \
-    __builtin_amdgcn_global_load_lds((const unsigned*)(Bp2 + (kk) * 32), (unsigned*)(Bs + (st) * 6144 + tid * 8 + 4096), 16, 0, 0);             \
+    __builtin_amdgcn_global_load_lds((const unsigned*)(A + aofs + (kk) * 32), (unsigned*)(As + (st) * 4096 + tid * 8), 16, 0, 0);                     \
+    __builtin_amdgcn_global_load_lds((const unsigned*)(A + aofs + 64 * DM + (kk) * 32), (unsigned*)(As + (st) * 4096 + tid * 8 + 2048), 16, 0, 0); \
+    __builtin_amdgcn_global_load_lds((const unsigned*)(Wg + bofs0 + (kk) * 32), (unsigned*)(Bs + (st) * 6144 + tid * 8), 16, 0, 0);                    \
+    __builtin_amdgcn_global_load_lds((const unsigned*)(Wg + bofs1 + (kk) * 32), (unsigned*)(Bs + (st) * 6144 + tid * 8 + 2048), 16, 0, 0);             \
+    __builtin_amdgcn_global_load_lds((const unsigned*)(Wg + bofs2 + (kk) * 32), (unsigned*)(Bs + (st) * 6144 + tid * 8 + 4096), 16, 0, 0);             \
   }
   GG_DMA(0, 0)
   GG_DMA(1, 1)
@@ -1108,27 +1199,28 @@
 }
 
 PHASE void phase_gemm_res(const bf16_t* A, int lda, const bf16_t* Wt, int K, const float* xin, float* xout,
-                        const float* ada_l, int gate_off, char* smem) {
-  float* Cs = (float*)smem;
-  const int tid = opaque_tid();
+                        const float* ada_l, int gate_off, char* smem0) {
+  const int T = opaque_tid512(), tid = T & 255, hf = vhalf();
+  float* Cs = (float*)(smem0 + hf * SMEM_BYTES);
   for (int it = 0;; ++it) {
     int tm, tn;
-    if (!tile_for(it, 256, 8, tm, tn)) break;
+    if (!tile_for_real(it, 256, 4, tm, tn)) break;
     const size_t row0 = (size_t)tm * 256;
     f32x4 acc[8][4];
-    gemm_tile256(tid, A + row0 * lda, lda, Wt + (size_t)(tn * 128) * K, K, K, smem, acc);
-    const float* gate = ada_l + (size_t)(row0 / SEQ) * ADAW + gate_off + tn * 128;
+    gemm_tile512(T, A + row0 * lda, lda, Wt + (size_t)(tn * 256) * K, K, K, smem0, acc);
+    const float* gate = ada_l + (size_t)(row0 / SEQ) * ADAW + gate_off;
     const int c4 = (tid & 31) * 4;
-    const float4 gv = *(const float4*)(gate + c4);
 #pragma unroll
     for (int ps = 0; ps < 2; ++ps) {
-      if (ps == 0) stage_half<0>(tid, Cs, acc); else stage_half<1>(tid, Cs, acc);
+      if (ps == 0) stage_half512<0>(T, Cs, acc); else stage_half512<1>(T, Cs, acc);
       __syncthreads();
 #pragma unroll 1
       for (int i = 0; i < 16; ++i) {
         const int r = (tid >> 5) + i * 8;
+        const int colb = TNC(r) * 128 + c4;
+        const float4 gv = *(const float4*)(gate + colb);
         const float4 cv = *(const float4*)(Cs + r * 132 + c4);
-        const size_t off = (row0 + RMAP(r, ps)) * DM + tn * 128 + c4;
+        const size_t off = GROW(r, ps) * DM + colb;
         const float4 xv = *(const float4*)(xin + off);
         *(float4*)(xout + off) = make_float4(xv.x + gv.x * cv.x, xv.y + gv.y * cv.y, xv.z + gv.z * cv.z, xv.w + gv.w * cv.w);
       }
@@ -1137,20 +1229,20 @@
   }
 }
 
-PHASE void phase_ffn_in(const Params& p, int l, char* smem) {
+PHASE void phase_ffn_in(const Params& p, int l, char* smem0) {
   const bf16_t* Wt = p.wt + (size_t)l * WLAYER + WFI;
-  float* Cs = (float*)smem;
-  const int tid = opaque_tid();
+  const int T = opaque_tid512(), tid = T & 255, hf = vhalf();
+  float* Cs = (float*)(smem0 + hf * SMEM_BYTES);
   for (int it = 0;; ++it) {
     int tm, tn;
-    if (!tile_for(it, 256, 44, tm, tn)) break;
+    if (!tile_for_real(it, 256, 22, tm, tn)) break;
     const size_t row0 = (size_t)tm * 256;
     f32x4 acc[8][4];
-    gemm_tile256(tid, p.h + row0 * DM, DM, Wt + (size_t)(tn * 128) * DM, DM, DM, smem, acc);
+    gemm_tile512(T, p.h + row0 * DM, DM, Wt + (size_t)(tn * 256) * DM, DM, DM, smem0, acc);
     const int ch = tid & 7;
 #pragma unroll
     for (int ps = 0; ps < 2; ++ps) {
-      if (ps == 0) stage_half<0>(tid, Cs, acc); else stage_half<1>(tid, Cs, acc);
+      if (ps == 0) stage_half512<0>(T, Cs, acc); else stage_half512<1>(T, Cs, acc);
       __syncthreads();
 #pragma unroll 1
       for (int i = 0; i < 4; ++i) {
@@ -1159,7 +1251,7 @@
         float o[8];
 #pragma unroll
         for (int e = 0; e < 8; ++e) { const float g = cp[e], uu = cp[64 + e]; o[e] = g * sigm(g) * uu; }
-        *(uint4*)(p.u + (row0 + RMAP(r, ps)) * FFH + tn * 64 + ch * 8) = PACK8(o);
+        *(uint4*)(p.u + GROW(r, ps) * FFH + TNC(r) * 64 + ch * 8) = PACK8(o);
       }
       __syncthreads();
     }
@@ -1228,8 +1320,9 @@
   __syncthreads();
 }
 
-__global__ void __launch_bounds__(256, 2) mega(Params p_in, int ph_lo, int ph_hi) {
-  extern __shared__ __attribute__((aligned(16))) char smem[];
+__global__ void __launch_bounds__(512, 2) mega(Params p_in, int ph_lo, int ph_hi) {
+  extern __shared__ __attribute__((aligned(16))) char smem0[];
+  char* smem = smem0 + vhalf() * SMEM_BYTES;
   cg::grid_group grid = cg::this_grid();
   const Params& p = p_in;
   bool first = true;
@@ -1249,14 +1342,14 @@
     const bf16_t* Wl = p.wt + (size_t)l * WLAYER;
     const float* xin = (l == 0) ? p.x : p.out;
     RUN(base + 0) { SYNC; phase_norm(xin, p.norm_mix_w + l * DM, ada_l, 0, 1024, p.h); }
-    RUN(base + 1) { SYNC; phase_gemm_in(p, l, smem); }
+    RUN(base + 1) { SYNC; phase_gemm_in(p, l, smem0); }
     RUN(base + 2) { if (l > 0) { SYNC; phase_vlo(p, l, smem); } }
     RUN(base + 3) { SYNC; phase_mix(p, l, smem); }
     RUN(base + 4) { SYNC; phase_merge(p, l, smem); }
-    RUN(base + 5) { SYNC; phase_gemm_res(p.u + 1024, US, Wl + WOUT, DM, xin, p.out, ada_l, 2048, smem); }
+    RUN(base + 5) { SYNC; phase_gemm_res(p.u + 1024, US, Wl + WOUT, DM, xin, p.out, ada_l, 2048, smem0); }
     RUN(base + 6) { SYNC; phase_norm(p.out, p.norm_ffn_w + l * DM, ada_l, 3072, 4096, p.h); }
-    RUN(base + 7) { SYNC; phase_ffn_in(p, l, smem); }
-    RUN(base + 8) { SYNC; phase_gemm_res(p.u, FFH, Wl + WFO, FFH, p.out, p.out, ada_l, 5120, smem); }
+    RUN(base + 7) { SYNC; phase_ffn_in(p, l, smem0); }
+    RUN(base + 8) { SYNC; phase_gemm_res(p.u, FFH, Wl + WFO, FFH, p.out, p.out, ada_l, 5120, smem0); }
   }
   RUN(NPHASE - 1) { SYNC; phase_final(p.out, p.final_norm_w); }
 }
@@ -1291,24 +1384,24 @@
 
   static int grid_blocks = 0;
   if (!grid_blocks) {
-    hipFuncSetAttribute((const void*)mega, hipFuncAttributeMaxDynamicSharedMemorySize, SMEM_BYTES);
+    hipFuncSetAttribute((const void*)mega, hipFuncAttributeMaxDynamicSharedMemorySize, 2 * SMEM_BYTES);
     int dev = 0, cus = 0, per_cu = 0;
     hipGetDevice(&dev);
     hipDeviceGetAttribute(&cus, hipDeviceAttributeMultiprocessorCount, dev);
-    hipOccupancyMaxActiveBlocksPerMultiprocessor(&per_cu, mega, 256, SMEM_BYTES);
-    if (per_cu > 2) per_cu = 2;
+    hipOccupancyMaxActiveBlocksPerMultiprocessor(&per_cu, mega, 512, 2 * SMEM_BYTES);
+    if (per_cu > 1) per_cu = 1;
     if (per_cu < 1) per_cu = 1;
     grid_blocks = cus * per_cu;
   }
 #if SINGLE_LAUNCH
   int lo = 0, hi = NPHASE;
   void* args[] = {&p, &lo, &hi};
-  hipError_t e = hipLaunchCooperativeKernel((void*)mega, dim3(grid_blocks), dim3(256), args, SMEM_BYTES, stream);
+  hipError_t e = hipLaunchCooperativeKernel((void*)mega, dim3(grid_blocks), dim3(512), args, 2 * SMEM_BYTES, stream);
   if (e != hipSuccess) fprintf(stderr, "cooperative launch failed: %s (grid %d)\n", hipGetErrorString(e), grid_blocks);
 #else
   for (int ph = 0; ph < NPHASE; ++ph) {
     if (ph == 3) continue;
-    hipLaunchKernelGGL(mega, dim3(grid_blocks), dim3(256), SMEM_BYTES, stream, p, ph, ph + 1);
+    hipLaunchKernelGGL(mega, dim3(grid_blocks), dim3(512), 2 * SMEM_BYTES, stream, p, ph, ph + 1);
   }
 #endif
 }
```

Result: no change. 11.06 ms (-1.4%).
